# Performance work log

Hardware: AMD Instinct MI355X
Metric: run time of the kernel (lower is better)

The kernel has to match this reference:

```python
"""Hybrid autoregressive decoder trunk: one inference step for a prompt group and a sample group that share the same weights.

Per layer (DEPTH layers; one here):
  ada = SiLU(c) @ w_ada + b_ada -> (shift, scale, gate), each (batch, D_MODEL)
  h   = RMSNorm(x) * (1 + scale) + shift
  ONE combined projection h @ w_in, whose columns are split into
     q/k/v for 3 dilated-attention head groups, the attention SiLU gate path,
     the mLSTM input x_m, the mLSTM SiLU gate path, the mLSTM output gate, the mLSTM
     input/forget gate pre-activations, and the two per-channel merge gates.
  Branch A: LongNet dilated sliding-window attention. Groups (window, dilation) =
     (128,1), (512,4), (2048,16), 8 heads x 64 each. A query at t attends to t, t-d, ..., t-window
     (129 keys, gathered by stride), with a T5 relative-position bias (32 log buckets,
     one table shared by all layers). The group outputs for head h are summed with weights
     softmax_g(logsumexp_g), i.e. proportional to each group's softmax denominator.
     The result is multiplied by SiLU(z_att) and projected 512 -> D_MODEL.
  Branch B: mLSTM (xLSTM). x_m -> causal depthwise conv (width 4) -> SiLU, giving q and k through
     per-head block-diagonal maps; v = x_m. Gates: exponential input gate, sigmoid forget gate,
     running-max stabiliser. Computed in chunkwise-parallel form, which is exact per token.
     The cell output is head-normed and sigmoid-o-gated, a learnable skip of the conv output is
     added, the sum is multiplied by SiLU(z_m), and projected 1024 -> D_MODEL.
  merged = sigmoid(g_att) * A + sigmoid(g_m) * B
  x     += gate * (merged @ w_out)
Final RMSNorm.

Inputs:
  x_prompt (BATCH,SEQ,D_MODEL)          x_sample (DEC_BATCH,DEC_SEQ,D_MODEL)
  cache_kv_w{128,512,2048}              (DEPTH,DEC_BATCH,min(W,PAST_LEN),2,8,64)
                                        last-W-positions K/V window buffers
  state_conv (DEPTH,DEC_BATCH,3,1024)   state_C (DEPTH,DEC_BATCH,4,256,128)
  state_n (DEPTH,DEC_BATCH,4,128)       state_m (DEPTH,DEC_BATCH,4)
  c_prompt (BATCH,D_MODEL)              c_sample (DEC_BATCH,D_MODEL)
  followed by the weights.

Returns the tuple:
  (y_prompt (BATCH,SEQ,D), y_sample (DEC_BATCH,DEC_SEQ,D),
   kv128_p (DEPTH,BATCH,min(128,SEQ),2,8,64),    kv128_s (DEPTH,DEC_BATCH,min(128,PAST_LEN),2,8,64),
   kv512_p (DEPTH,BATCH,min(512,SEQ),2,8,64),    kv512_s (DEPTH,DEC_BATCH,min(512,PAST_LEN),2,8,64),
   kv2048_p (DEPTH,BATCH,min(2048,SEQ),2,8,64),  kv2048_s (DEPTH,DEC_BATCH,min(2048,PAST_LEN),2,8,64),
   conv_p (DEPTH,BATCH,3,1024),                  conv_s (DEPTH,DEC_BATCH,3,1024),
   C_p (DEPTH,BATCH,4,256,128),                  C_s (DEPTH,DEC_BATCH,4,256,128),
   n_p (DEPTH,BATCH,4,128),                      n_s (DEPTH,DEC_BATCH,4,128),
   m_p (DEPTH,BATCH,4),                          m_s (DEPTH,DEC_BATCH,4))
"""
import jax, jax.numpy as jnp
from jax import lax
import numpy as np

D_MODEL = 1024
BATCH = 2
SEQ = 8192
DEPTH = 1
DEC_BATCH = 32
DEC_SEQ = 8
PAST_LEN = 16384

ATT_GROUPS = ((128, 1), (512, 4), (2048, 16))
N_GROUPS = 3
ATT_HEADS = 8
ATT_HEAD_DIM = 64
ATT_WIDTH = ATT_HEADS * ATT_HEAD_DIM
WIN_STEPS = 128
ATT_SCALE = ATT_HEAD_DIM ** -0.5
N_BUCKETS = 32
MAX_DISTANCE = 2048
N_BIAS_HEADS = N_GROUPS * ATT_HEADS
M_HEADS = 4
M_WIDTH = D_MODEL
M_V_DIM = M_WIDTH // M_HEADS
M_QK_DIM = M_V_DIM // 2
CONV_WIDTH = 4
M_CHUNK = 64
EPS = 1e-6
PROJ_SIZES = (N_GROUPS * ATT_WIDTH, N_GROUPS * ATT_WIDTH, N_GROUPS * ATT_WIDTH, ATT_WIDTH,
              M_WIDTH, M_WIDTH, M_WIDTH, M_HEADS, M_HEADS, D_MODEL, D_MODEL)
PROJ_WIDTH = sum(PROJ_SIZES)


def _t5_bucket(dist):
    n = np.asarray(dist).astype(np.int64)
    max_exact = N_BUCKETS // 2
    nf = np.maximum(n, 1).astype(np.float32)
    large = max_exact + (np.log(nf / max_exact) / np.log(np.float32(MAX_DISTANCE / max_exact))
                         * (N_BUCKETS - max_exact)).astype(np.int64)
    large = np.minimum(large, N_BUCKETS - 1)
    return np.where(n < max_exact, n, large).astype(np.int32)


def _rmsnorm(x, gain):
    x32 = x.astype(jnp.float32)
    return x32 * lax.rsqrt(jnp.mean(x32 * x32, -1, keepdims=True) + EPS) * gain


def _head_norm(h, weight):
    mu = jnp.mean(h, -1, keepdims=True)
    hc = h - mu
    hn = hc * lax.rsqrt(jnp.mean(hc * hc, -1, keepdims=True) + EPS)
    B, S = h.shape[:2]
    return hn.reshape(B, S, -1) * weight


def _dilated_prompt(q, k, v, tbl, d):
    """q,k,v (B,S,H,E); tbl (N_BUCKETS,H). Position p = u*d + r: for each residue r the dilated
    window is a contiguous band of WIN_STEPS+1 along u, swept in banded blocks of WIN_STEPS."""
    f32 = jnp.float32
    B, S, H, E = q.shape
    U = S // d
    nb = -(-U // WIN_STEPS)
    Up = nb * WIN_STEPS

    def res(t):
        t = t.astype(f32).reshape(B, U, d, H, E)
        return jnp.pad(t, ((0, 0), (0, Up - U), (0, 0), (0, 0), (0, 0)))

    def band(t):
        tp = jnp.pad(res(t), ((0, 0), (WIN_STEPS, 0), (0, 0), (0, 0), (0, 0)))
        prev = tp[:, :Up].reshape(B, nb, WIN_STEPS, d, H, E)
        cur = tp[:, WIN_STEPS:].reshape(B, nb, WIN_STEPS, d, H, E)
        return jnp.concatenate([prev, cur], axis=2)

    qr = res(q).reshape(B, nb, WIN_STEPS, d, H, E)
    kb, vb = band(k), band(v)
    qi = np.arange(WIN_STEPS)[:, None]
    kj = np.arange(2 * WIN_STEPS)[None, :]
    dist = qi - kj + WIN_STEPS
    in_band = (dist >= 0) & (dist <= WIN_STEPS)
    bucket = _t5_bucket(np.clip(dist, 0, WIN_STEPS) * d)
    bias = jnp.transpose(tbl[bucket], (2, 0, 1)).astype(f32)
    key_u = np.arange(nb)[:, None] * WIN_STEPS - WIN_STEPS + kj
    mask = in_band[None] & (key_u >= 0)[:, None, :]
    logits = jnp.einsum('bnqrhe,bnkrhe->bnrhqk', qr, kb) * ATT_SCALE + bias
    logits = jnp.where(mask[None, :, None, None], logits, -jnp.inf)
    mx = jnp.max(logits, -1, keepdims=True)
    p = jnp.exp(logits - mx)
    s = jnp.sum(p, -1)
    o = jnp.einsum('bnrhqk,bnkrhe->bnqrhe', p, vb) / jnp.transpose(s, (0, 1, 4, 2, 3))[..., None]
    lse = jnp.transpose(mx[..., 0] + jnp.log(s), (0, 1, 4, 2, 3))
    o = o.reshape(B, Up, d, H, E)[:, :U].reshape(B, S, H, E)
    lse = lse.reshape(B, Up, d, H)[:, :U].reshape(B, S, H)
    return o, lse


def _dilated_sample(q, k, v, buf, tbl, d):
    """q,k,v (DB,T,H,E) at positions P..P+T-1; buf (DB,Lb,2,H,E) holds positions P-Lb..P-1."""
    f32 = jnp.float32
    DB, T, H, E = q.shape
    Lb = buf.shape[1]
    kc = jnp.concatenate([buf[:, :, 0].astype(f32), k.astype(f32)], axis=1)
    vc = jnp.concatenate([buf[:, :, 1].astype(f32), v.astype(f32)], axis=1)
    J = WIN_STEPS + 1
    idx = Lb + np.arange(T)[:, None] - d * np.arange(J)[None, :]
    valid = idx >= 0
    idx_c = np.maximum(idx, 0)
    kg = kc[:, idx_c]
    vg = vc[:, idx_c]
    bias = jnp.transpose(tbl[_t5_bucket(d * np.arange(J))], (1, 0)).astype(f32)
    logits = jnp.einsum('bthe,btjhe->bhtj', q.astype(f32), kg) * ATT_SCALE + bias[None, :, None, :]
    logits = jnp.where(valid[None, None], logits, -jnp.inf)
    mx = jnp.max(logits, -1, keepdims=True)
    p = jnp.exp(logits - mx)
    s = jnp.sum(p, -1)
    o = jnp.einsum('bhtj,btjhe->bthe', p, vg) / jnp.transpose(s, (0, 2, 1))[..., None]
    lse = jnp.transpose(mx[..., 0] + jnp.log(s), (0, 2, 1))
    new_buf = jnp.concatenate([buf.astype(f32), jnp.stack([k.astype(f32), v.astype(f32)], axis=2)], axis=1)[:, T:]
    return o, lse, new_buf


def _mlstm(q, k, v, i_pre, f_pre, C0, n0, m0, chunk):
    """Stabilised mLSTM, chunkwise-parallel and exact per token.
    q,k (B,S,NH,DK); v (B,S,NH,DV); i_pre,f_pre (B,S,NH); C0 (B,NH,DV,DK); n0 (B,NH,DK); m0 (B,NH)."""
    f32 = jnp.float32
    B, S, NH, DK = q.shape
    DV = v.shape[-1]
    nc = S // chunk
    q = q.astype(f32) * (DK ** -0.5)
    logf = jax.nn.log_sigmoid(f_pre.astype(f32))

    def blocks(t):
        return jnp.swapaxes(t.astype(f32).reshape((B, nc, chunk) + t.shape[2:]), 0, 1).swapaxes(2, 3)

    xs = (blocks(q), blocks(k), blocks(v), blocks(i_pre), blocks(logf))
    causal = np.tril(np.ones((chunk, chunk), dtype=bool))

    def step(carry, inp):
        C, n, m = carry
        qc, kc, vc, ic, lfc = inp
        b = jnp.cumsum(lfc, axis=-1)
        Dm = jnp.where(causal, b[..., :, None] - b[..., None, :] + ic[..., None, :], -jnp.inf)
        inter = b + m[..., None]
        m_t = jnp.maximum(jnp.max(Dm, -1), inter)
        w_intra = jnp.exp(Dm - m_t[..., None])
        w_inter = jnp.exp(inter - m_t)
        sc = jnp.einsum('bhtk,bhsk->bhts', qc, kc) * w_intra
        num = jnp.einsum('bhts,bhsv->bhtv', sc, vc) + w_inter[..., None] * jnp.einsum('bhvk,bhtk->bhtv', C, qc)
        den = jnp.sum(sc, -1) + w_inter * jnp.einsum('bhk,bhtk->bht', n, qc)
        h = num / jnp.maximum(jnp.abs(den), jnp.exp(-m_t))[..., None]
        bL = b[..., -1]
        g = bL[..., None] - b + ic
        m_new = jnp.maximum(bL + m, jnp.max(g, -1))
        wk = jnp.exp(g - m_new[..., None])
        wC = jnp.exp(bL + m - m_new)
        C = wC[..., None, None] * C + jnp.einsum('bhs,bhsv,bhsk->bhvk', wk, vc, kc)
        n = wC[..., None] * n + jnp.einsum('bhs,bhsk->bhk', wk, kc)
        return (C, n, m_new), h

    (C, n, m), hs = lax.scan(step, (C0.astype(f32), n0.astype(f32), m0.astype(f32)), xs)
    h = jnp.transpose(hs, (1, 0, 3, 2, 4)).reshape(B, S, NH, DV)
    return h, C, n, m


def _layer(x, c, lp, rel_table, conv_prev, C0, n0, m0, kv_bufs, chunk):
    (norm_gain, w_ada, b_ada, w_in, b_if, conv_w, conv_b, w_mq, w_mk,
     m_norm, m_skip, w_pa, w_pm, w_out) = lp
    f32 = jnp.float32
    B, S, _ = x.shape
    ada = jax.nn.silu(c.astype(f32)) @ w_ada + b_ada
    shift, scale, gate = jnp.split(ada, 3, axis=-1)
    h = _rmsnorm(x, norm_gain) * (1.0 + scale[:, None]) + shift[:, None]
    proj = h @ w_in
    offs = [int(o) for o in np.cumsum(PROJ_SIZES)[:-1]]
    q_a, k_a, v_a, z_a, x_m, z_m, o_m, i_pre, f_pre, g_a, g_m = jnp.split(proj, offs, axis=-1)
    grp = (B, S, N_GROUPS, ATT_HEADS, ATT_HEAD_DIM)
    q_a, k_a, v_a = q_a.reshape(grp), k_a.reshape(grp), v_a.reshape(grp)

    outs, lses, new_bufs = [], [], []
    for g, (win, dil) in enumerate(ATT_GROUPS):
        tbl = rel_table[:, g * ATT_HEADS:(g + 1) * ATT_HEADS]
        if kv_bufs is None:
            o, lse = _dilated_prompt(q_a[:, :, g], k_a[:, :, g], v_a[:, :, g], tbl, dil)
            keep = min(win, S)
            buf = jnp.stack([k_a[:, S - keep:, g], v_a[:, S - keep:, g]], axis=2)
        else:
            o, lse, buf = _dilated_sample(q_a[:, :, g], k_a[:, :, g], v_a[:, :, g], kv_bufs[g], tbl, dil)
        outs.append(o)
        lses.append(lse)
        new_bufs.append(buf)
    alpha = jax.nn.softmax(jnp.stack(lses, 0), axis=0)
    o_att = jnp.sum(alpha[..., None] * jnp.stack(outs, 0), axis=0).reshape(B, S, ATT_WIDTH)
    a_branch = (o_att * jax.nn.silu(z_a)) @ w_pa

    conv_in = jnp.concatenate([conv_prev.astype(f32), x_m], axis=1)
    conv = conv_b + sum(conv_w[j] * conv_in[:, j:j + S] for j in range(CONV_WIDTH))
    c_act = jax.nn.silu(conv)
    new_conv = conv_in[:, S:]
    ch = c_act.reshape(B, S, M_HEADS, M_V_DIM)
    mq = jnp.einsum('bshe,hed->bshd', ch, w_mq)
    mk = jnp.einsum('bshe,hed->bshd', ch, w_mk)
    mv = x_m.reshape(B, S, M_HEADS, M_V_DIM)
    hcell, C, n, m = _mlstm(mq, mk, mv, i_pre + b_if[:M_HEADS], f_pre + b_if[M_HEADS:], C0, n0, m0, chunk)
    m_out = (jax.nn.sigmoid(o_m) * _head_norm(hcell, m_norm) + m_skip * c_act) * jax.nn.silu(z_m)
    m_branch = m_out @ w_pm

    merged = jax.nn.sigmoid(g_a) * a_branch + jax.nn.sigmoid(g_m) * m_branch
    y = x + gate[:, None] * (merged @ w_out)
    return y, new_bufs, new_conv, C, n, m


def setup_inputs(seed: int = 0) -> dict:
    key = jax.random.key(seed)
    ks = jax.random.split(key, 32)
    f32 = jnp.float32

    def nrm(k, shape, s):
        return jax.random.normal(k, shape, f32) * s

    lb = [min(w, PAST_LEN) for w, _ in ATT_GROUPS]
    kv_shape = lambda L: (DEPTH, DEC_BATCH, L, 2, ATT_HEADS, ATT_HEAD_DIM)
    b_i = nrm(ks[26], (DEPTH, M_HEADS), 0.1)
    b_f = 3.0 + jnp.linspace(0.0, 3.0, M_HEADS, dtype=f32)[None] + nrm(ks[27], (DEPTH, M_HEADS), 0.1)
    return {
        "x_prompt": nrm(ks[0], (BATCH, SEQ, D_MODEL), 1.0),
        "x_sample": nrm(ks[1], (DEC_BATCH, DEC_SEQ, D_MODEL), 1.0),
        "cache_kv_w128": nrm(ks[2], kv_shape(lb[0]), 1.0),
        "cache_kv_w512": nrm(ks[3], kv_shape(lb[1]), 1.0),
        "cache_kv_w2048": nrm(ks[4], kv_shape(lb[2]), 1.0),
        "state_conv": nrm(ks[5], (DEPTH, DEC_BATCH, CONV_WIDTH - 1, M_WIDTH), 1.0),
        "state_C": nrm(ks[6], (DEPTH, DEC_BATCH, M_HEADS, M_V_DIM, M_QK_DIM), 1.0),
        "state_n": nrm(ks[7], (DEPTH, DEC_BATCH, M_HEADS, M_QK_DIM), 1.0),
        "state_m": nrm(ks[8], (DEPTH, DEC_BATCH, M_HEADS), 0.5),
        "c_prompt": nrm(ks[9], (BATCH, D_MODEL), 1.0),
        "c_sample": nrm(ks[10], (DEC_BATCH, D_MODEL), 1.0),
        "rel_table": nrm(ks[11], (N_BUCKETS, N_BIAS_HEADS), 0.5),
        "norm_gain": 1.0 + nrm(ks[12], (DEPTH, D_MODEL), 0.1),
        "w_ada": nrm(ks[13], (DEPTH, D_MODEL, 3 * D_MODEL), 0.3 * D_MODEL ** -0.5),
        "b_ada": nrm(ks[14], (DEPTH, 3 * D_MODEL), 0.02),
        "w_in": nrm(ks[15], (DEPTH, D_MODEL, PROJ_WIDTH), D_MODEL ** -0.5),
        "b_if": jnp.concatenate([b_i, b_f], axis=-1),
        "conv_w": nrm(ks[16], (DEPTH, CONV_WIDTH, M_WIDTH), CONV_WIDTH ** -0.5),
        "conv_b": nrm(ks[17], (DEPTH, M_WIDTH), 0.02),
        "w_mq": nrm(ks[18], (DEPTH, M_HEADS, M_V_DIM, M_QK_DIM), M_V_DIM ** -0.5),
        "w_mk": nrm(ks[19], (DEPTH, M_HEADS, M_V_DIM, M_QK_DIM), M_V_DIM ** -0.5),
        "m_norm": 1.0 + nrm(ks[20], (DEPTH, M_WIDTH), 0.1),
        "m_skip": 1.0 + nrm(ks[21], (DEPTH, M_WIDTH), 0.1),
        "w_pa": nrm(ks[22], (DEPTH, ATT_WIDTH, D_MODEL), ATT_WIDTH ** -0.5),
        "w_pm": nrm(ks[23], (DEPTH, M_WIDTH, D_MODEL), M_WIDTH ** -0.5),
        "w_out": nrm(ks[24], (DEPTH, D_MODEL, D_MODEL), D_MODEL ** -0.5),
        "final_gain": 1.0 + nrm(ks[25], (D_MODEL,), 0.1),
    }


def reference(x_prompt, x_sample, cache_kv_w128, cache_kv_w512, cache_kv_w2048, state_conv, state_C,
              state_n, state_m, c_prompt, c_sample, rel_table, norm_gain, w_ada, b_ada, w_in, b_if,
              conv_w, conv_b, w_mq, w_mk, m_norm, m_skip, w_pa, w_pm, w_out, final_gain):
    f32 = jnp.float32
    B, S = x_prompt.shape[:2]
    T = x_sample.shape[1]
    names = ('kv128', 'kv512', 'kv2048', 'conv', 'C', 'n', 'm')
    new_p = {nm: [] for nm in names}
    new_s = {nm: [] for nm in names}
    xp, xs = x_prompt, x_sample
    for l in range(DEPTH):
        lp = (norm_gain[l], w_ada[l], b_ada[l], w_in[l], b_if[l], conv_w[l], conv_b[l], w_mq[l], w_mk[l],
              m_norm[l], m_skip[l], w_pa[l], w_pm[l], w_out[l])
        xp, bufs, cv, C, n, m = _layer(
            xp, c_prompt, lp, rel_table,
            jnp.zeros((B, CONV_WIDTH - 1, M_WIDTH), f32),
            jnp.zeros((B, M_HEADS, M_V_DIM, M_QK_DIM), f32),
            jnp.zeros((B, M_HEADS, M_QK_DIM), f32),
            jnp.zeros((B, M_HEADS), f32),
            None, min(M_CHUNK, S))
        for nm, val in zip(names, (bufs[0], bufs[1], bufs[2], cv, C, n, m)):
            new_p[nm].append(val)
        xs, bufs, cv, C, n, m = _layer(
            xs, c_sample, lp, rel_table, state_conv[l], state_C[l], state_n[l], state_m[l],
            (cache_kv_w128[l], cache_kv_w512[l], cache_kv_w2048[l]), T)
        for nm, val in zip(names, (bufs[0], bufs[1], bufs[2], cv, C, n, m)):
            new_s[nm].append(val)
    sp = {nm: jnp.stack(v, 0) for nm, v in new_p.items()}
    ss = {nm: jnp.stack(v, 0) for nm, v in new_s.items()}
    y_prompt = _rmsnorm(xp, final_gain).astype(x_prompt.dtype)
    y_sample = _rmsnorm(xs, final_gain).astype(x_sample.dtype)
    return (y_prompt, y_sample, sp['kv128'], ss['kv128'], sp['kv512'], ss['kv512'], sp['kv2048'], ss['kv2048'],
            sp['conv'], ss['conv'], sp['C'], ss['C'], sp['n'], ss['n'], sp['m'], ss['m'])
```

## Files before the change

### kernel.hip

```cpp
#include <hip/hip_runtime.h>
#include <cstdio>
#include <cstdint>
namespace pg8 {
#define PG8_LAS __attribute__((address_space(3)))
typedef unsigned short bf16_t;
typedef short bf16x8 __attribute__((ext_vector_type(8)));
typedef float f32x4 __attribute__((ext_vector_type(4)));
typedef unsigned u32x4 __attribute__((ext_vector_type(4)));
constexpr int BM = 256, BK = 64, HALF = 128, HTB = HALF * BK * 2  , STAGE_BYTES = 8 * HTB, NXCD = 8, WGM = 8;

__host__ __device__ __forceinline__ int lds_byte(int r, int c) { const int st = (r >> 4) * 2 + (c >> 5), rr = r & 15, cc = c & 31, ob = rr * 64 + cc * 2; return st * 1024 + (ob ^ (((ob >> 9) & 1) << 5)); }
__host__ __device__ __forceinline__ void stage_rc(int b, int& R, int& C) { const int st = b / 1024, sb = b % 1024, swz = sb ^ (((sb >> 9) & 1) << 5); R = (st >> 1) * 16 + swz / 64; C = (st & 1) * 32 + (swz % 64) / 2; }
__host__ __device__ __forceinline__ int perm32(int rho) { const int n = rho >> 4, i = rho & 15; return 8 * (i >> 2) + 4 * n + (i & 3); }

struct Unit { int pm, pn; };
struct Gemm { const bf16_t* A; const bf16_t* Bt; int M, N, K, lda, a_pn_off; };

struct StaticOrder {
    int nM, nN, nwg, G, c;
    __host__ __device__ void init(int M, int N, int G_, int c_) { nM = M / BM; nN = N / BM; nwg = nM * nN; G = G_; c = c_; }
    __host__ __device__ bool next(int i, Unit& u) const {
        const long L = (long)i * G + c; if (L >= nwg) return false;
        int wgid = (int)L; { const int q = nwg / NXCD, r = nwg % NXCD, xcd = wgid % NXCD, off = wgid / NXCD; wgid = (xcd < r ? xcd * (q + 1) : r * (q + 1) + (xcd - r) * q) + off; }
        const int nig = WGM * nN, gid = wgid / nig, fm = gid * WGM, gsz = (nM - fm) < WGM ? (nM - fm) : WGM;
        u.pm = fm + ((wgid % nig) % gsz); u.pn = (wgid % nig) / gsz; return true;
    }
    __device__ __forceinline__ void a_ready(const Unit&) const {}
    __device__ __forceinline__ void done(const Unit&) const {}
};

typedef float cvt_f32x2_t __attribute__((ext_vector_type(2))); typedef __bf16 cvt_bf16x2_t __attribute__((ext_vector_type(2)));
__device__ __forceinline__ unsigned cvt_pk_bf16(float lo, float hi) { cvt_f32x2_t v = {lo, hi}; cvt_bf16x2_t b = __builtin_convertvector(v, cvt_bf16x2_t); return __builtin_bit_cast(unsigned, b); }
template <class Epi, class Sched, bool ALIGN_EPI = false, bool SP2 = false>
__device__ __forceinline__ void gemm_phase(PG8_LAS unsigned char* lds, const Gemm g, const Sched& S, const Epi& E) {
    const int tid = threadIdx.x, wid = __builtin_amdgcn_readfirstlane(tid >> 6), lane = tid & 63, wr = wid >> 2, wc = wid & 3, fr = lane & 15, fq = lane >> 4;
    const int K = g.K, nt = K / BK;
    unsigned voffA[2], voffB[2];
#pragma unroll
    for (int i = 0; i < 2; ++i) { int R, C; stage_rc(tid * 16 + i * 8192, R, C); const int Rb = Epi::PERM ? ((R & ~31) + perm32(R & 31)) : R;
        voffA[i] = (unsigned)(R * g.lda + C) * 2u; voffB[i] = (unsigned)(Rb * K + C) * 2u; }
    const size_t kstep = (size_t)(BK * 2);
    const size_t hstepA = (size_t)HALF * g.lda * 2, hstepB = (size_t)HALF * K * 2;
    const size_t tstepA = 2 * hstepA, tstepB = 2 * hstepB;
    const size_t apn = (size_t)g.a_pn_off * 2;
    const unsigned ldsw = (unsigned)wid * 1024u;
    const int aoff = lds_byte(wr * 64 + fr, fq * 8), boff = lds_byte(wc * 32 + fr, fq * 8);
#define PG8_SA(b, h) (((b) * 2 + (h)) * HTB)
#define PG8_SB(b, h) ((4 + (b) * 2 + (h)) * HTB)
#define PG8_STAGE(bufoff, gbase, voff) do { _Pragma("unroll") for (int _i = 0; _i < 2; ++_i) \
        __builtin_amdgcn_global_load_lds((const unsigned*)((const char*)(gbase) + (voff)[_i]), (PG8_LAS unsigned*)(lds + (bufoff) + ldsw + _i * 8192), 16, 0, 0); } while (0)
#define PG8_LDA(dst, b, h) do { _Pragma("unroll") for (int m = 0; m < 4; ++m) _Pragma("unroll") for (int k = 0; k < 2; ++k) dst[m][k] = *(const PG8_LAS bf16x8*)(lds + PG8_SA(b, h) + aoff + m * 2048 + k * 1024); } while (0)
#define PG8_LDB(dst, b, h) do { _Pragma("unroll") for (int n = 0; n < 2; ++n) _Pragma("unroll") for (int k = 0; k < 2; ++k) dst[n][k] = *(const PG8_LAS bf16x8*)(lds + PG8_SB(b, h) + boff + n * 2048 + k * 1024); } while (0)
#define PG8_MMA(ai, bj, At, Bt) do { __builtin_amdgcn_s_setprio(1); _Pragma("unroll") for (int m = 0; m < 4; ++m) _Pragma("unroll") for (int n = 0; n < 2; ++n) _Pragma("unroll") for (int k = 0; k < 2; ++k) \
        acc[ai][bj][m][n] = __builtin_amdgcn_mfma_f32_16x16x32_bf16(Bt[n][k], At[m][k], acc[ai][bj][m][n], 0, 0, 0); __builtin_amdgcn_s_setprio(0); } while (0)
#define PG8_WAIT_V(n) asm volatile("s_waitcnt vmcnt(" #n ")" ::: "memory")
#define PG8_WAIT_L(n) asm volatile("s_waitcnt lgkmcnt(" #n ")" ::: "memory")
#define PG8_BAR __builtin_amdgcn_s_barrier()
#define PG8_SCHED __builtin_amdgcn_sched_barrier(0)
    Unit cur, nxt; int ui = 0;
    if (!S.next(0, cur)) return;
    f32x4 acc[2][2][4][2];
#pragma unroll
    for (int a = 0; a < 2; ++a)
#pragma unroll
        for (int b = 0; b < 2; ++b)
#pragma unroll
            for (int m = 0; m < 4; ++m)
#pragma unroll
                for (int n = 0; n < 2; ++n) acc[a][b][m][n] = (f32x4){0.f, 0.f, 0.f, 0.f};
    bf16x8 At[4][2], B0[2][2], B1[2][2];
    const char* cA = (const char*)g.A + (size_t)cur.pm * tstepA + (size_t)cur.pn * apn; const char* cB = (const char*)g.Bt + (size_t)cur.pn * tstepB;
    S.a_ready(cur);
    if constexpr (SP2) {
        PG8_STAGE(PG8_SB(0, 0), cB, voffB); PG8_STAGE(PG8_SB(0, 1), cB + hstepB, voffB); PG8_STAGE(PG8_SA(0, 0), cA, voffA); PG8_STAGE(PG8_SA(0, 1), cA + hstepA, voffA);
        if (wr == 1) PG8_BAR;
        PG8_WAIT_V(2); PG8_BAR;
        PG8_STAGE(PG8_SB(1, 0), cB + kstep, voffB); PG8_STAGE(PG8_SA(1, 0), cA + kstep, voffA); PG8_STAGE(PG8_SB(1, 1), cB + hstepB + kstep, voffB);
        PG8_WAIT_V(6); PG8_BAR;
    } else {
        PG8_STAGE(PG8_SB(0, 0), cB, voffB); PG8_STAGE(PG8_SA(0, 0), cA, voffA); PG8_STAGE(PG8_SB(0, 1), cB + hstepB, voffB); PG8_STAGE(PG8_SA(0, 1), cA + hstepA, voffA);
        if (wr == 1) PG8_BAR;
        PG8_WAIT_V(4); PG8_BAR;
        PG8_STAGE(PG8_SB(1, 0), cB + kstep, voffB); PG8_STAGE(PG8_SA(1, 0), cA + kstep, voffA); PG8_STAGE(PG8_SB(1, 1), cB + hstepB + kstep, voffB);
        PG8_WAIT_V(6); PG8_BAR;
    }
    for (;;) {
        const bool has_next = S.next(ui + 1, nxt);
        const char* nA = has_next ? (const char*)g.A + (size_t)nxt.pm * tstepA + (size_t)nxt.pn * apn : cA; const char* nB = has_next ? (const char*)g.Bt + (size_t)nxt.pn * tstepB : cB;
#pragma nounroll
        for (int t = 0; t < nt; t += 2) {
            const bool last = (t == nt - 2);
            const char* a1 = cA + (size_t)(t + 1) * kstep;
            const char* a2 = last ? nA : cA + (size_t)(t + 2) * kstep; const char* b2 = last ? nB : cB + (size_t)(t + 2) * kstep;
            const char* a3 = a2 + kstep; const char* b3 = b2 + kstep;
            if (last && has_next) S.a_ready(nxt);
            if constexpr (SP2) {
            PG8_LDB(B0, 0, 0); PG8_LDB(B1, 0, 1); PG8_SCHED; PG8_LDA(At, 0, 0); PG8_STAGE(PG8_SA(1, 1), a1 + hstepA, voffA);
            PG8_WAIT_V(8); PG8_WAIT_L(0); PG8_BAR; PG8_MMA(0, 0, At, B0); PG8_MMA(0, 1, At, B1); PG8_BAR; PG8_SCHED;
            PG8_LDA(At, 0, 1); PG8_STAGE(PG8_SB(0, 0), b2, voffB); PG8_STAGE(PG8_SB(0, 1), b2 + hstepB, voffB); PG8_STAGE(PG8_SA(0, 0), a2, voffA);
            PG8_WAIT_V(8); PG8_WAIT_L(0); PG8_BAR; PG8_MMA(1, 0, At, B0); PG8_MMA(1, 1, At, B1); PG8_BAR; PG8_SCHED;
            PG8_LDB(B0, 1, 0); PG8_LDB(B1, 1, 1); PG8_SCHED; PG8_LDA(At, 1, 0); PG8_STAGE(PG8_SA(0, 1), a2 + hstepA, voffA);
            PG8_WAIT_V(8); PG8_WAIT_L(0); PG8_BAR; PG8_MMA(0, 0, At, B0); PG8_MMA(0, 1, At, B1); PG8_BAR; PG8_SCHED;
            PG8_LDA(At, 1, 1); PG8_STAGE(PG8_SB(1, 0), b3, voffB); PG8_STAGE(PG8_SB(1, 1), b3 + hstepB, voffB); PG8_STAGE(PG8_SA(1, 0), a3, voffA);
            PG8_WAIT_V(8); PG8_WAIT_L(0); PG8_BAR; PG8_MMA(1, 0, At, B0); PG8_MMA(1, 1, At, B1); PG8_BAR; PG8_SCHED;
            } else {
            PG8_LDB(B0, 0, 0); PG8_SCHED; PG8_LDA(At, 0, 0); PG8_STAGE(PG8_SA(1, 1), a1 + hstepA, voffA);
            PG8_WAIT_L(8); PG8_BAR; PG8_WAIT_L(0); PG8_MMA(0, 0, At, B0); PG8_BAR; PG8_SCHED;
            PG8_LDB(B1, 0, 1); PG8_STAGE(PG8_SB(0, 0), b2, voffB);
            PG8_BAR; PG8_WAIT_L(0); PG8_MMA(0, 1, At, B1); PG8_BAR;
            PG8_LDA(At, 0, 1); PG8_STAGE(PG8_SA(0, 0), a2, voffA);
            PG8_BAR; PG8_WAIT_L(0); PG8_MMA(1, 0, At, B0); PG8_BAR; PG8_SCHED;
            PG8_STAGE(PG8_SB(0, 1), b2 + hstepB, voffB);
            PG8_WAIT_V(6); PG8_BAR; PG8_MMA(1, 1, At, B1); PG8_BAR;
            PG8_LDB(B0, 1, 0); PG8_SCHED; PG8_LDA(At, 1, 0); PG8_STAGE(PG8_SA(0, 1), a2 + hstepA, voffA);
            PG8_WAIT_L(8); PG8_BAR; PG8_WAIT_L(0); PG8_MMA(0, 0, At, B0); PG8_BAR; PG8_SCHED;
            PG8_LDB(B1, 1, 1); PG8_STAGE(PG8_SB(1, 0), b3, voffB);
            PG8_BAR; PG8_WAIT_L(0); PG8_MMA(0, 1, At, B1); PG8_BAR;
            PG8_LDA(At, 1, 1); PG8_STAGE(PG8_SA(1, 0), a3, voffA);
            PG8_BAR; PG8_WAIT_L(0); PG8_MMA(1, 0, At, B0); PG8_BAR; PG8_SCHED;
            PG8_STAGE(PG8_SB(1, 1), b3 + hstepB, voffB);
            PG8_WAIT_V(6); PG8_BAR; PG8_MMA(1, 1, At, B1); PG8_BAR;
            }
        }
        if constexpr (ALIGN_EPI) { if (wr == 0) PG8_BAR; }
        if constexpr (!Epi::AFTER_DRAIN) { E(acc, cur, wr, wc, fr, fq); S.done(cur); }
        if (!has_next) break;
#pragma unroll
        for (int a = 0; a < 2; ++a)
#pragma unroll
            for (int b = 0; b < 2; ++b)
#pragma unroll
                for (int m = 0; m < 4; ++m)
#pragma unroll
                    for (int n = 0; n < 2; ++n) acc[a][b][m][n] = (f32x4){0.f, 0.f, 0.f, 0.f};
        cur = nxt; cA = nA; cB = nB; ++ui;
        if constexpr (ALIGN_EPI) { if (wr == 1) PG8_BAR; }
    }
    PG8_WAIT_V(0);
    if constexpr (!ALIGN_EPI) { if (wr == 0) PG8_BAR; }
    PG8_BAR;
    if constexpr (Epi::AFTER_DRAIN) { E.fused(acc, cur, wr, wc, fr, fq, lds, wid, lane); S.done(cur); }
#undef PG8_SA
#undef PG8_SB
#undef PG8_STAGE
#undef PG8_LDA
#undef PG8_LDB
#undef PG8_MMA
#undef PG8_WAIT_V
#undef PG8_WAIT_L
#undef PG8_BAR
#undef PG8_SCHED
}
}

constexpr int DMODEL = 1024;
constexpr int NBP = 2, SEQ = 8192, MP = NBP * SEQ;
constexpr int DBS = 32, TS = 8, MS = DBS * TS;
constexpr int M = MP + MS;
constexpr int PROJ_W = 10248, NREG = 10240;
constexpr int NBATCH = NBP + DBS;
constexpr float EPS = 1e-6f;
enum { I_XP = 0, I_XS, I_KV128, I_KV512, I_KV2048, I_SCONV, I_SC, I_SN, I_SM, I_CP, I_CS, I_REL, I_NG, I_WADA, I_BADA, I_WIN, I_BIF,
       I_CONVW, I_CONVB, I_WMQ, I_WMK, I_MNORM, I_MSKIP, I_WPA, I_WPM, I_WOUT, I_FG, N_IN };
constexpr size_t O_YP = 0;
constexpr size_t O_YS = O_YP + (size_t)MP * 1024;
constexpr size_t O_KV128P = O_YS + (size_t)MS * 1024;
constexpr size_t O_KV128S = O_KV128P + (size_t)NBP * 128 * 1024;
constexpr size_t O_KV512P = O_KV128S + (size_t)DBS * 128 * 1024;
constexpr size_t O_KV512S = O_KV512P + (size_t)NBP * 512 * 1024;
constexpr size_t O_KV2048P = O_KV512S + (size_t)DBS * 512 * 1024;
constexpr size_t O_KV2048S = O_KV2048P + (size_t)NBP * 2048 * 1024;
constexpr size_t O_CONVP = O_KV2048S + (size_t)DBS * 2048 * 1024;
constexpr size_t O_CONVS = O_CONVP + (size_t)NBP * 3 * 1024;
constexpr size_t O_CSTP = O_CONVS + (size_t)DBS * 3 * 1024;
constexpr size_t O_CSTS = O_CSTP + (size_t)NBP * 4 * 256 * 128;
constexpr size_t O_NP = O_CSTS + (size_t)DBS * 4 * 256 * 128;
constexpr size_t O_NS = O_NP + (size_t)NBP * 4 * 128;
constexpr size_t O_MP = O_NS + (size_t)DBS * 4 * 128;
constexpr size_t O_MS = O_MP + (size_t)NBP * 4;
constexpr size_t O_END = O_MS + (size_t)DBS * 4;

constexpr size_t wsal(size_t x) { return (x + 65535) & ~(size_t)65535; }
constexpr size_t WS_CTL = 0, CTL_ZERO_BYTES = 1u << 20;
constexpr size_t WS_WIN = wsal(WS_CTL + CTL_ZERO_BYTES);
constexpr size_t WS_WQK = wsal(WS_WIN + (size_t)NREG * 1024 * 2);
constexpr size_t WS_WPA = wsal(WS_WQK + (size_t)1024 * 256 * 2);
constexpr size_t WS_WPM = wsal(WS_WPA + (size_t)1024 * 512 * 2);
constexpr size_t WS_WOUT = wsal(WS_WPM + (size_t)1024 * 1024 * 2);
constexpr size_t WS_ADAP = wsal(WS_WOUT + (size_t)1024 * 1024 * 2);
constexpr size_t WS_GATE = wsal(WS_ADAP + (size_t)4 * NBATCH * 3072 * 4);
constexpr size_t WS_GATES = wsal(WS_GATE + (size_t)NBATCH * 1024 * 4);
constexpr size_t WS_HN = wsal(WS_GATES + (size_t)M * 8 * 4);
constexpr size_t WS_QKV = wsal(WS_HN + (size_t)M * 1024 * 2);
constexpr size_t WS_ZA = wsal(WS_QKV + (size_t)M * 4608 * 2);
constexpr size_t WS_XM = wsal(WS_ZA + (size_t)M * 512 * 2);
constexpr size_t WS_ZM = wsal(WS_XM + (size_t)M * 1024 * 2);
constexpr size_t WS_OM = wsal(WS_ZM + (size_t)M * 1024 * 2);
constexpr size_t WS_GA = wsal(WS_OM + (size_t)M * 1024 * 2);
constexpr size_t WS_GM = wsal(WS_GA + (size_t)M * 1024 * 2);
constexpr size_t WS_CACT = wsal(WS_GM + (size_t)M * 1024 * 2);
constexpr size_t WS_QM = wsal(WS_CACT + (size_t)M * 1024 * 2);
constexpr size_t WS_KM = wsal(WS_QM + (size_t)M * 512 * 2);
constexpr size_t WS_OG = wsal(WS_KM + (size_t)M * 512 * 2);
constexpr size_t WS_LSE = wsal(WS_OG + (size_t)M * 1536 * 2);
constexpr size_t WS_A3 = wsal(WS_LSE + (size_t)M * 24 * 4);
constexpr size_t WS_A4 = wsal(WS_A3 + (size_t)M * 512 * 2);
constexpr size_t WS_PA = wsal(WS_A4 + (size_t)M * 1024 * 2);
constexpr size_t WS_MRG = wsal(WS_PA + (size_t)M * 1024 * 2);
constexpr int NCH = 64, LCH = 128, NUNIT = NBP * 4 * NCH;
constexpr size_t WS_DCP = wsal(WS_MRG + (size_t)M * 1024 * 2);
constexpr size_t WS_DNP = wsal(WS_DCP + (size_t)NUNIT * 32768 * 2);
constexpr size_t WS_CHST = wsal(WS_DNP + (size_t)NUNIT * 128 * 4);
constexpr size_t WS_CPREV = wsal(WS_CHST + (size_t)NUNIT * 2 * 4);
constexpr size_t WS_NPREV = wsal(WS_CPREV + (size_t)NUNIT * 32768 * 2);
constexpr size_t WS_MPREV = wsal(WS_NPREV + (size_t)NUNIT * 128 * 4);
constexpr size_t WS_SSQ = wsal(WS_MPREV + (size_t)NUNIT * 4);
constexpr size_t WS_END = wsal(WS_SSQ + (size_t)M * 16 * 4);
constexpr int CW_BAR = 4096;

constexpr int RING_BYTES = 131072, LDSCTL_OFF = RING_BYTES, MISC_OFF = LDSCTL_OFF + 320, LDS_BYTES = 147456;
constexpr int NWAVES = 8, NTHREADS = 512;

#define GAS __attribute__((address_space(1)))
#define LAS __attribute__((address_space(3)))
typedef unsigned short bf16;
typedef unsigned v4u __attribute__((ext_vector_type(4)));
typedef unsigned v2u __attribute__((ext_vector_type(2)));
typedef float f32x4 __attribute__((ext_vector_type(4)));
typedef float f32x16 __attribute__((ext_vector_type(16)));
typedef short bf16x8 __attribute__((ext_vector_type(8)));
typedef short s16x4 __attribute__((ext_vector_type(4)));
typedef GAS unsigned gu32;
#define RLX_AGENT __ATOMIC_RELAXED, __HIP_MEMORY_SCOPE_AGENT
#define LDS_WAIT() asm volatile("s_waitcnt lgkmcnt(0)" ::: "memory")
#define VM_WAIT() asm volatile("s_waitcnt vmcnt(0)" ::: "memory")
__device__ __forceinline__ unsigned f2bf(float f) { unsigned u = __builtin_bit_cast(unsigned, f); return (u + 0x7fffu + ((u >> 16) & 1u)) >> 16; }
__device__ __forceinline__ unsigned pk2(float lo, float hi) { return f2bf(lo) | (f2bf(hi) << 16); }
__device__ __forceinline__ float bflo(unsigned w) { return __builtin_bit_cast(float, w << 16); }
__device__ __forceinline__ float bfhi(unsigned w) { return __builtin_bit_cast(float, w & 0xffff0000u); }
__device__ __forceinline__ float bf1(bf16 h) { return __builtin_bit_cast(float, (unsigned)h << 16); }
__device__ __forceinline__ float fast_rcp(float x) { return __builtin_amdgcn_rcpf(x); }
__device__ __forceinline__ float sigmoidf_(float x) { return fast_rcp(1.f + __expf(-x)); }
__device__ __forceinline__ float siluf_(float x) { return x * sigmoidf_(x); }
__device__ __forceinline__ float logsigmoidf_(float x) { return fminf(x, 0.f) - log1pf(__expf(-fabsf(x))); }
__device__ __forceinline__ float wave_sum(float v) {
#pragma unroll
    for (int o = 1; o < 64; o <<= 1) v += __shfl_xor(v, o);
    return v;
}
__device__ __forceinline__ float wave_max(float v) {
#pragma unroll
    for (int o = 1; o < 64; o <<= 1) v = fmaxf(v, __shfl_xor(v, o));
    return v;
}
#define XB_TMO      128
#define XB_XCNT(j)  (256  + 64 * (j))
#define XB_XSUB(j)  (1280 + 64 * (j))
#define XB_XGEN(j)  (2304 + 64 * (j))
#define XB_TOP      3328
#define XB_TOPGEN   3392
#define XCD_BAR_WORDS 3456
#define XB_SPIN_CAP (1u << 18)

__device__ __forceinline__ unsigned xb_ld(unsigned* p)              { return __hip_atomic_load(p, __ATOMIC_RELAXED, __HIP_MEMORY_SCOPE_AGENT); }
__device__ __forceinline__ unsigned xb_add(unsigned* p, unsigned v) { return __hip_atomic_fetch_add(p, v, __ATOMIC_RELAXED, __HIP_MEMORY_SCOPE_AGENT); }
__device__ __forceinline__ unsigned xb_xcc_id() { return (unsigned)__builtin_amdgcn_s_getreg((3 << 11) | 20) & 0xFu; }
#define XB_SPIN(cond, bar) do { unsigned _sp = 0; while (cond) { __builtin_amdgcn_s_sleep(1); \
    if ((++_sp & 255u) == 0u) { if (xb_ld(&(bar)[XB_TMO])) break; if (_sp > XB_SPIN_CAP) { atomicAdd(&(bar)[XB_TMO], 1u); break; } } } } while (0)

struct XcdBarrier {
    unsigned* bar; unsigned x;
    volatile LAS unsigned* st;
};

__device__ __forceinline__ XcdBarrier xcd_barrier_post(unsigned* bar, volatile LAS unsigned* st) {
    XcdBarrier b; b.bar = bar; b.x = xb_xcc_id(); b.st = st;
    if (threadIdx.x == 0) (void)xb_add(&bar[XB_XCNT(b.x)], 1u);
    return b;
}
__device__ __forceinline__ void xcd_barrier_complete(unsigned* bar, unsigned x, unsigned& nloc, unsigned& nx) {
    const unsigned G = gridDim.x * gridDim.y * gridDim.z;
    unsigned sum, cnt, mine, sp = 0u;
    for (;;) {
        sum = 0u; cnt = 0u; mine = 0u;
#pragma unroll
        for (unsigned j = 0; j < 16; ++j) { const unsigned c = xb_ld(&bar[XB_XCNT(j)]); sum += c; cnt += (c > 0u) ? 1u : 0u; mine = (j == x) ? c : mine; }
        if (sum == G) break;
        __builtin_amdgcn_s_sleep(1);
        if ((++sp & 255u) == 0u) { if (xb_ld(&bar[XB_TMO])) break; if (sp > XB_SPIN_CAP) { atomicAdd(&bar[XB_TMO], 1u); break; } }
    }
    nloc = mine > 0u ? mine : 1u; nx = cnt > 0u ? cnt : 1u;
}

__device__ __forceinline__ void xcd_barrier(const XcdBarrier& b) {
    asm volatile("s_waitcnt vmcnt(0)" ::: "memory");
    __syncthreads();
    if (threadIdx.x == 0) {
        unsigned* bar = b.bar;
        __builtin_amdgcn_s_waitcnt(0);
        unsigned nloc = b.st[0], nx = b.st[1];
        if (nloc == 0u) { xcd_barrier_complete(bar, b.x, nloc, nx); b.st[0] = nloc; b.st[1] = nx; }
        const unsigned old = xb_add(&bar[XB_XSUB(b.x)], 1u);
        const unsigned gen = old / nloc;
        if (old + 1u == (gen + 1u) * nloc) {
            __builtin_amdgcn_fence(__ATOMIC_RELEASE, "agent");
            asm volatile("s_waitcnt vmcnt(0)" ::: "memory");
            const unsigned og = xb_add(&bar[XB_TOP], 1u);
            const unsigned tg = og / nx;
            if (og + 1u == (tg + 1u) * nx) xb_add(&bar[XB_TOPGEN], 1u);
            else XB_SPIN(xb_ld(&bar[XB_TOPGEN]) == tg, bar);
            __builtin_amdgcn_fence(__ATOMIC_ACQUIRE, "agent");
            xb_add(&bar[XB_XGEN(b.x)], 1u);
            asm volatile("s_waitcnt vmcnt(0)" ::: "memory");
        } else {
            XB_SPIN(xb_ld(&bar[XB_XGEN(b.x)]) == gen, bar);
            __builtin_amdgcn_fence(__ATOMIC_ACQUIRE, "agent");
            asm volatile("s_waitcnt vmcnt(0)" ::: "memory");
        }
    }
    __syncthreads();
}

struct Args { const float* in[N_IN]; float* out; unsigned char* ws; int ph_lo, ph_hi; };
struct Frame {
    LAS unsigned char* lds;
    volatile LAS unsigned* MISC;
    gu32* ctl;
    int tid, lane, wave, vcu, G;
};

__device__ __forceinline__ void transpose_item(const float* W, int ldw, int c0, int k0, bf16* WT, int ldt, int r0, float s, LAS float* scr, int lane) {
#pragma unroll 8
    for (int i = 0; i < 32; ++i) { const int kk = 2 * i + (lane >> 5); scr[kk * 33 + (lane & 31)] = W[(size_t)(k0 + kk) * ldw + c0 + (lane & 31)]; }
    LDS_WAIT(); asm volatile("" ::: "memory");
    const int c = lane & 7;
#pragma unroll
    for (int j = 0; j < 4; ++j) { const int n = (lane >> 3) + 8 * j; const LAS float* p = scr + (8 * c) * 33 + n;
        v4u o; o.x = pk2(p[0 * 33] * s, p[1 * 33] * s); o.y = pk2(p[2 * 33] * s, p[3 * 33] * s); o.z = pk2(p[4 * 33] * s, p[5 * 33] * s); o.w = pk2(p[6 * 33] * s, p[7 * 33] * s);
        *(GAS v4u*)(WT + (size_t)(r0 + n) * ldt + k0 + 8 * c) = o; }
    LDS_WAIT(); asm volatile("" ::: "memory");
}
__device__ __forceinline__ void ada_item(const Args& a, Frame& F, int item) {
    const int nt = item % 48, ks = item / 48, n0 = nt * 64, k0 = ks * 256;
    LAS float* sc = (LAS float*)F.lds;
    LAS float* red = sc + 34 * 256;
    for (int i = F.tid; i < 34 * 256; i += NTHREADS) { const int b = i >> 8, k = i & 255;
        const float c = (b < 2) ? a.in[I_CP][b * 1024 + k0 + k] : a.in[I_CS][(b - 2) * 1024 + k0 + k];
        sc[i] = siluf_(c); }
    __syncthreads();
    const int cl = F.tid & 63, kg = F.tid >> 6;
    float acc[34];
#pragma unroll
    for (int b = 0; b < 34; ++b) acc[b] = 0.f;
    const float* w = a.in[I_WADA] + (size_t)(k0 + kg * 32) * 3072 + n0 + cl;
    for (int kk = 0; kk < 32; kk += 4) {
        const float w0 = w[(size_t)(kk + 0) * 3072], w1 = w[(size_t)(kk + 1) * 3072], w2 = w[(size_t)(kk + 2) * 3072], w3 = w[(size_t)(kk + 3) * 3072];
#pragma unroll
        for (int b = 0; b < 34; ++b) { const f32x4 s = *(const LAS f32x4*)(sc + b * 256 + kg * 32 + kk); acc[b] += s.x * w0 + s.y * w1 + s.z * w2 + s.w * w3; }
    }
#pragma unroll
    for (int b = 0; b < 34; ++b) red[(kg * 34 + b) * 64 + cl] = acc[b];
    __syncthreads();
    float* adap = (float*)(a.ws + WS_ADAP);
    for (int i = F.tid; i < 34 * 64; i += NTHREADS) { const int b = i >> 6, c = i & 63; float s = 0.f;
#pragma unroll
        for (int g = 0; g < 8; ++g) s += red[(g * 34 + b) * 64 + c];
        adap[(size_t)(ks * 34 + b) * 3072 + n0 + c] = s; }
    __syncthreads();
}
constexpr int CP_ROWS0 = DBS * 120, CP_ROWS1 = DBS * 504, CP_ROWS2 = DBS * 2040, CP_ROWS = CP_ROWS0 + CP_ROWS1 + CP_ROWS2;
__device__ __forceinline__ void p0_prologue(const Args& a, Frame& F) {
    if (F.vcu < 192) ada_item(a, F, F.vcu);
    LAS float* scr = (LAS float*)(F.lds + F.wave * 16384);
    const int gw = F.vcu * NWAVES + F.wave, NGW = F.G * NWAVES;
    constexpr int I_IN = 16 * 320, I_QK = 128, I_PA = 8 * 32, I_PM = 16 * 32, I_OUT = 16 * 32, NITEMS = I_IN + I_QK + I_PA + I_PM + I_OUT;
    for (int it = gw; it < NITEMS; it += NGW) {
        int r = it;
        if (r < I_IN) { const int kb = r / 320, nb = r % 320; const int c0 = 32 * nb + (32 * nb >= 8192 ? 8 : 0);
            transpose_item(a.in[I_WIN], PROJ_W, c0, 64 * kb, (bf16*)(a.ws + WS_WIN), 1024, 32 * nb, 1.f, scr, F.lane); continue; } r -= I_IN;
        if (r < I_QK) { const int isk = r >> 6, hd = (r >> 4) & 3, kb = (r >> 2) & 3, nb = r & 3;
            transpose_item(a.in[isk ? I_WMK : I_WMQ] + (size_t)hd * 256 * 128, 128, 32 * nb, 64 * kb, (bf16*)(a.ws + WS_WQK), 256, hd * 256 + isk * 128 + 32 * nb, isk ? 1.f : 0.08838834764831845f, scr, F.lane); continue; } r -= I_QK;
        if (r < I_PA) { const int kb = r / 32, nb = r % 32; transpose_item(a.in[I_WPA], 1024, 32 * nb, 64 * kb, (bf16*)(a.ws + WS_WPA), 512, 32 * nb, 1.f, scr, F.lane); continue; } r -= I_PA;
        if (r < I_PM) { const int kb = r / 32, nb = r % 32; transpose_item(a.in[I_WPM], 1024, 32 * nb, 64 * kb, (bf16*)(a.ws + WS_WPM), 1024, 32 * nb, 1.f, scr, F.lane); continue; } r -= I_PM;
        { const int kb = r / 32, nb = r % 32; transpose_item(a.in[I_WOUT], 1024, 32 * nb, 64 * kb, (bf16*)(a.ws + WS_WOUT), 1024, 32 * nb, 1.f, scr, F.lane); }
    }
    for (int it = gw; it < CP_ROWS / 4; it += NGW) {
        int row = it * 4; const float* src; float* dst; int Lb, per;
        if (row < CP_ROWS0) { src = a.in[I_KV128]; dst = a.out + O_KV128S; Lb = 128; per = 120; }
        else if (row < CP_ROWS0 + CP_ROWS1) { row -= CP_ROWS0; src = a.in[I_KV512]; dst = a.out + O_KV512S; Lb = 512; per = 504; }
        else { row -= CP_ROWS0 + CP_ROWS1; src = a.in[I_KV2048]; dst = a.out + O_KV2048S; Lb = 2048; per = 2040; }
        const int b = row / per, j = row % per;
        const f32x4* s4 = (const f32x4*)(src + ((size_t)b * Lb + j + 8) * 1024) + F.lane; f32x4* d4 = (f32x4*)(dst + ((size_t)b * Lb + j) * 1024) + F.lane;
        f32x4 v[16];
#pragma unroll
        for (int q = 0; q < 16; ++q) v[q] = __builtin_nontemporal_load(s4 + 64 * q);
#pragma unroll
        for (int q = 0; q < 16; ++q) __builtin_nontemporal_store(v[q], d4 + 64 * q);
    }
}

__device__ __forceinline__ void p1_hprep(const Args& a, Frame& F) {
    LAS float* mod = (LAS float*)F.lds;
    LAS float* W8 = mod + 4096;
    const float* adap = (const float*)(a.ws + WS_ADAP); const float* bada = a.in[I_BADA];
    for (int i = F.tid; i < 4096; i += NTHREADS) { const int b = i >> 11, which = (i >> 10) & 1, e = i & 1023; const int n = (which == 0 ? 1024 : 0) + e;
        float s = bada[n];
#pragma unroll
        for (int ks = 0; ks < 4; ++ks) s += adap[(size_t)(ks * 34 + b) * 3072 + n];
        mod[i] = which == 0 ? 1.f + s : s; }
    for (int i = F.tid; i < 8192; i += NTHREADS) { const int e = i >> 3, c = i & 7; W8[i] = a.in[I_WIN][(size_t)e * PROJ_W + 8192 + c]; }
    float* gate = (float*)(a.ws + WS_GATE);
    for (int i = F.vcu * NTHREADS + F.tid; i < NBATCH * 1024; i += F.G * NTHREADS) { const int b = i >> 10, n = 2048 + (i & 1023); float s = bada[n];
#pragma unroll
        for (int ks = 0; ks < 4; ++ks) s += adap[(size_t)(ks * 34 + b) * 3072 + n];
        gate[i] = s; }
    __syncthreads();
    const int gw = F.vcu * NWAVES + F.wave, NGW = F.G * NWAVES;
    const float* ng = a.in[I_NG];
    bf16* HN = (bf16*)(a.ws + WS_HN); float* GT = (float*)(a.ws + WS_GATES);
    for (int r = gw; r < M; r += NGW) {
        const float* xrow = r < MP ? a.in[I_XP] + (size_t)r * 1024 : a.in[I_XS] + (size_t)(r - MP) * 1024;
        f32x4 v[4]; float ssq = 0.f;
#pragma unroll
        for (int j = 0; j < 4; ++j) { v[j] = ((const f32x4*)xrow)[64 * j + F.lane]; ssq += (v[j].x * v[j].x + v[j].y * v[j].y) + (v[j].z * v[j].z + v[j].w * v[j].w); }
        const float rstd = rsqrtf(wave_sum(ssq) * (1.f / 1024.f) + EPS);
        float g[8];
#pragma unroll
        for (int c = 0; c < 8; ++c) g[c] = 0.f;
#pragma unroll
        for (int j = 0; j < 4; ++j) {
            const int e = 4 * (64 * j + F.lane);
            const f32x4 gn = *(const f32x4*)(ng + e);
            f32x4 sc1, sh;
            if (r < MP) { const int b = r >> 13; sc1 = *(const LAS f32x4*)(mod + (b * 2 + 0) * 1024 + e); sh = *(const LAS f32x4*)(mod + (b * 2 + 1) * 1024 + e); }
            else { const int b = 2 + ((r - MP) >> 3); sc1 = *(const f32x4*)(bada + 1024 + e); sh = *(const f32x4*)(bada + e);
#pragma unroll
                for (int ks = 0; ks < 4; ++ks) { sc1 += *(const f32x4*)(adap + (size_t)(ks * 34 + b) * 3072 + 1024 + e); sh += *(const f32x4*)(adap + (size_t)(ks * 34 + b) * 3072 + e); }
                sc1 += 1.f; }
            const f32x4 h = v[j] * rstd * gn * sc1 + sh;
            v2u o; o.x = pk2(h.x, h.y); o.y = pk2(h.z, h.w);
            *(v2u*)(HN + (size_t)r * 1024 + e) = o;
#pragma unroll
            for (int q = 0; q < 4; ++q) { const f32x4 w0 = *(const LAS f32x4*)(W8 + (e + q) * 8), w1 = *(const LAS f32x4*)(W8 + (e + q) * 8 + 4); const float hq = h[q];
                g[0] += hq * w0.x; g[1] += hq * w0.y; g[2] += hq * w0.z; g[3] += hq * w0.w; g[4] += hq * w1.x; g[5] += hq * w1.y; g[6] += hq * w1.z; g[7] += hq * w1.w; }
        }
#pragma unroll
        for (int c = 0; c < 8; ++c) g[c] = wave_sum(g[c]);
        if (F.lane == 0) { *(f32x4*)(GT + (size_t)r * 8) = (f32x4){g[0], g[1], g[2], g[3]}; *(f32x4*)(GT + (size_t)r * 8 + 4) = (f32x4){g[4], g[5], g[6], g[7]}; }
    }
}

struct EpiG1 {
    static constexpr bool PERM = true, AFTER_DRAIN = false;
    unsigned char* ws; float* out;
    template <int ACT> __device__ __forceinline__ void store(const pg8::f32x4 (&acc)[2][2][4][2], bf16* dst, int ldc, int row0, int col0) const {
#pragma unroll
        for (int ai = 0; ai < 2; ++ai)
#pragma unroll
            for (int m = 0; m < 4; ++m) { bf16* rowp = dst + (size_t)(row0 + ai * 128 + m * 16) * ldc + col0;
#pragma unroll
                for (int bj = 0; bj < 2; ++bj) { pg8::f32x4 v0 = acc[ai][bj][m][0], v1 = acc[ai][bj][m][1];
                    if (ACT == 1) {
#pragma unroll
                        for (int q = 0; q < 4; ++q) { v0[q] = siluf_(v0[q]); v1[q] = siluf_(v1[q]); } }
                    if (ACT == 2) {
#pragma unroll
                        for (int q = 0; q < 4; ++q) { v0[q] = sigmoidf_(v0[q]); v1[q] = sigmoidf_(v1[q]); } }
                    v4u w; w.x = pg8::cvt_pk_bf16(v0[0], v0[1]); w.y = pg8::cvt_pk_bf16(v0[2], v0[3]); w.z = pg8::cvt_pk_bf16(v1[0], v1[1]); w.w = pg8::cvt_pk_bf16(v1[2], v1[3]);
                    *(v4u*)(rowp + bj * 128) = w; } }
    }
    __device__ __forceinline__ void operator()(const pg8::f32x4 (&acc)[2][2][4][2], const pg8::Unit& u, int wr, int wc, int fr, int fq) const {
        const int pn = u.pn, row0 = u.pm * 256 + wr * 64 + fr, cin = wc * 32 + 8 * fq;
        if (pn < 18) store<0>(acc, (bf16*)(ws + WS_QKV), 4608, row0, pn * 256 + cin);
        else if (pn < 20) store<1>(acc, (bf16*)(ws + WS_ZA), 512, row0, (pn - 18) * 256 + cin);
        else if (pn < 24) store<0>(acc, (bf16*)(ws + WS_XM), 1024, row0, (pn - 20) * 256 + cin);
        else if (pn < 28) store<1>(acc, (bf16*)(ws + WS_ZM), 1024, row0, (pn - 24) * 256 + cin);
        else if (pn < 32) store<2>(acc, (bf16*)(ws + WS_OM), 1024, row0, (pn - 28) * 256 + cin);
        else if (pn < 36) store<2>(acc, (bf16*)(ws + WS_GA), 1024, row0, (pn - 32) * 256 + cin);
        else store<2>(acc, (bf16*)(ws + WS_GM), 1024, row0, (pn - 36) * 256 + cin);
        if (pn >= 6 && pn < 18) {
            const int isv = (pn - 6) / 6, gi = ((pn - 6) % 6) >> 1, half = (pn - 6) & 1, keep = 128 << (2 * gi);
            const int t0 = (u.pm & 31) * 256;
            if (u.pm == 64 || t0 + 256 > SEQ - keep) {
                float* kvp = out + (gi == 0 ? O_KV128P : gi == 1 ? O_KV512P : O_KV2048P); float* kvs = out + (gi == 0 ? O_KV128S : gi == 1 ? O_KV512S : O_KV2048S);
                const int dcol = isv * 512 + half * 256 + cin;
#pragma unroll
                for (int ai = 0; ai < 2; ++ai)
#pragma unroll
                    for (int m = 0; m < 4; ++m) { const int r = row0 + ai * 128 + m * 16; float* drow = nullptr;
                        if (r < MP) { const int b = r >> 13, t = r & (SEQ - 1); if (t >= SEQ - keep) drow = kvp + ((size_t)b * keep + (t - (SEQ - keep))) * 1024; }
                        else { const int rs = r - MP, b = rs >> 3, t = rs & 7; drow = kvs + ((size_t)b * keep + (keep - 8 + t)) * 1024; }
                        if (drow) {
#pragma unroll
                            for (int bj = 0; bj < 2; ++bj) { *(pg8::f32x4*)(drow + dcol + bj * 128) = acc[ai][bj][m][0]; *(pg8::f32x4*)(drow + dcol + bj * 128 + 4) = acc[ai][bj][m][1]; } } }
            }
        }
        if (pn >= 20 && pn < 24 && (u.pm == 64 || (u.pm & 31) == 31)) {
            const int dcol = (pn - 20) * 256 + cin;
#pragma unroll
            for (int ai = 0; ai < 2; ++ai)
#pragma unroll
                for (int m = 0; m < 4; ++m) { const int r = row0 + ai * 128 + m * 16; float* drow = nullptr;
                    if (r < MP) { const int b = r >> 13, t = r & (SEQ - 1); if (t >= SEQ - 3) drow = out + O_CONVP + ((size_t)b * 3 + (t - (SEQ - 3))) * 1024; }
                    else { const int rs = r - MP, b = rs >> 3, t = rs & 7; if (t >= 5) drow = out + O_CONVS + ((size_t)b * 3 + (t - 5)) * 1024; }
                    if (drow) {
#pragma unroll
                        for (int bj = 0; bj < 2; ++bj) { *(pg8::f32x4*)(drow + dcol + bj * 128) = acc[ai][bj][m][0]; *(pg8::f32x4*)(drow + dcol + bj * 128 + 4) = acc[ai][bj][m][1]; } } }
        }
    }
};

__device__ __forceinline__ void conv_item(const Args& a, Frame& F, int item) {
    const bf16* XM = (const bf16*)(a.ws + WS_XM); bf16* CA = (bf16*)(a.ws + WS_CACT);
    const float* cw = a.in[I_CONVW]; const float* cb = a.in[I_CONVB]; const float* sconv = a.in[I_SCONV];
    const int cc = F.tid & 127, c0 = 8 * cc, rg = F.tid >> 7;
    float w[4][8], bias[8];
#pragma unroll
    for (int j = 0; j < 4; ++j) { const f32x4 x0 = *(const f32x4*)(cw + j * 1024 + c0), x1 = *(const f32x4*)(cw + j * 1024 + c0 + 4);
        w[j][0] = x0.x; w[j][1] = x0.y; w[j][2] = x0.z; w[j][3] = x0.w; w[j][4] = x1.x; w[j][5] = x1.y; w[j][6] = x1.z; w[j][7] = x1.w; }
    { const f32x4 x0 = *(const f32x4*)(cb + c0), x1 = *(const f32x4*)(cb + c0 + 4); bias[0] = x0.x; bias[1] = x0.y; bias[2] = x0.z; bias[3] = x0.w; bias[4] = x1.x; bias[5] = x1.y; bias[6] = x1.z; bias[7] = x1.w; }
    for (int i = 0; i < 16; ++i) {
        const int r = item * 64 + rg * 16 + i;
        int t, bs = 0; const bool samp = r >= MP;
        if (!samp) t = r & (SEQ - 1); else { t = (r - MP) & 7; bs = (r - MP) >> 3; }
        float acc[8];
#pragma unroll
        for (int q = 0; q < 8; ++q) acc[q] = bias[q];
#pragma unroll
        for (int j = 0; j < 4; ++j) {
            const int tp = t - 3 + j;
            float x[8];
            if (tp >= 0) { const v4u u = *(const v4u*)(XM + (size_t)(r - 3 + j) * 1024 + c0);
                x[0] = bflo(u.x); x[1] = bfhi(u.x); x[2] = bflo(u.y); x[3] = bfhi(u.y); x[4] = bflo(u.z); x[5] = bfhi(u.z); x[6] = bflo(u.w); x[7] = bfhi(u.w); }
            else if (samp) { const float* s = sconv + ((size_t)bs * 3 + (3 + tp)) * 1024 + c0; const f32x4 x0 = *(const f32x4*)s, x1 = *(const f32x4*)(s + 4);
                x[0] = x0.x; x[1] = x0.y; x[2] = x0.z; x[3] = x0.w; x[4] = x1.x; x[5] = x1.y; x[6] = x1.z; x[7] = x1.w; }
            else {
#pragma unroll
                for (int q = 0; q < 8; ++q) x[q] = 0.f; }
#pragma unroll
            for (int q = 0; q < 8; ++q) acc[q] += w[j][q] * x[q];
        }
        v4u o; o.x = pk2(siluf_(acc[0]), siluf_(acc[1])); o.y = pk2(siluf_(acc[2]), siluf_(acc[3])); o.z = pk2(siluf_(acc[4]), siluf_(acc[5])); o.w = pk2(siluf_(acc[6]), siluf_(acc[7]));
        *(v4u*)(CA + (size_t)r * 1024 + c0) = o;
    }
}

__device__ __forceinline__ int t5_bucket(int n) {
    if (n < 16) return n;
    int b = 16;
    b += (n >= 22) + (n >= 30) + (n >= 40) + (n >= 54) + (n >= 73) + (n >= 99) + (n >= 134) + (n >= 182) + (n >= 246) + (n >= 332) + (n >= 450) + (n >= 609) + (n >= 825) + (n >= 1117) + (n >= 1513);
    return b;
}

__device__ __forceinline__ void attn_valu_task(const Args& a, Frame& F, int row, int g, int h, LAS float* pscr) {
    const bf16* QKV = (const bf16*)(a.ws + WS_QKV);
    const int d = 1 << (2 * g), Lb = 128 << (2 * g);
    const bool samp = row >= MP;
    const int b = samp ? (row - MP) >> 3 : row >> 13, t = samp ? (row - MP) & 7 : row & (SEQ - 1);
    const float* cache = a.in[g == 0 ? I_KV128 : g == 1 ? I_KV512 : I_KV2048];
    const float* rel = a.in[I_REL];
    const int jj = F.lane >> 2, eq = F.lane & 3;
    float q[16];
    { const bf16* qp = QKV + (size_t)row * 4608 + g * 512 + h * 64 + 16 * eq; const v4u u0 = *(const v4u*)qp, u1 = *(const v4u*)(qp + 8);
      q[0] = bflo(u0.x); q[1] = bfhi(u0.x); q[2] = bflo(u0.y); q[3] = bfhi(u0.y); q[4] = bflo(u0.z); q[5] = bfhi(u0.z); q[6] = bflo(u0.w); q[7] = bfhi(u0.w);
      q[8] = bflo(u1.x); q[9] = bfhi(u1.x); q[10] = bflo(u1.y); q[11] = bfhi(u1.y); q[12] = bflo(u1.z); q[13] = bfhi(u1.z); q[14] = bflo(u1.w); q[15] = bfhi(u1.w); }
    float s[9]; float mx = -INFINITY;
#pragma unroll
    for (int it = 0; it < 9; ++it) {
        const int j = 16 * it + jj; float dot = 0.f; bool valid = j <= 128;
        const int p = (samp ? Lb + t : t) - d * j;
        valid = valid && p >= 0;
        if (valid) {
            if (samp && p < Lb) { const float* kp = cache + (((size_t)b * Lb + p) * 2 + 0) * 512 + h * 64 + 16 * eq;
#pragma unroll
                for (int c = 0; c < 4; ++c) { const f32x4 kv = *(const f32x4*)(kp + 4 * c); dot += q[4 * c] * kv.x + q[4 * c + 1] * kv.y + q[4 * c + 2] * kv.z + q[4 * c + 3] * kv.w; } }
            else { const int krow = samp ? MP + b * 8 + (p - Lb) : b * SEQ + p; const bf16* kp = QKV + (size_t)krow * 4608 + 1536 + g * 512 + h * 64 + 16 * eq; const v4u u0 = *(const v4u*)kp, u1 = *(const v4u*)(kp + 8);
                dot = q[0] * bflo(u0.x) + q[1] * bfhi(u0.x) + q[2] * bflo(u0.y) + q[3] * bfhi(u0.y) + q[4] * bflo(u0.z) + q[5] * bfhi(u0.z) + q[6] * bflo(u0.w) + q[7] * bfhi(u0.w)
                    + q[8] * bflo(u1.x) + q[9] * bfhi(u1.x) + q[10] * bflo(u1.y) + q[11] * bfhi(u1.y) + q[12] * bflo(u1.z) + q[13] * bfhi(u1.z) + q[14] * bflo(u1.w) + q[15] * bfhi(u1.w); }
        }
        dot += __shfl_xor(dot, 1); dot += __shfl_xor(dot, 2);
        const float bias = rel[t5_bucket(d * (j <= 128 ? j : 128)) * 24 + g * 8 + h];
        s[it] = valid ? dot * 0.125f + bias : -INFINITY;
        mx = fmaxf(mx, s[it]);
    }
    mx = wave_max(mx);
    float l = 0.f;
#pragma unroll
    for (int it = 0; it < 9; ++it) { const float p = __expf(s[it] - mx); s[it] = p; if (eq == 0) { l += p; const int j = 16 * it + jj; if (j <= 128) pscr[j] = p; } }
    l = wave_sum(l);
    LDS_WAIT(); asm volatile("" ::: "memory");
    float o = 0.f;
    const int jmax = samp ? 128 : min(128, t / d);
    for (int j = 0; j <= jmax; ++j) {
        const int p = (samp ? Lb + t : t) - d * j; float vv;
        if (samp && p < Lb) vv = cache[(((size_t)b * Lb + p) * 2 + 1) * 512 + h * 64 + F.lane];
        else { const int vrow = samp ? MP + b * 8 + (p - Lb) : b * SEQ + p; vv = bf1(QKV[(size_t)vrow * 4608 + 3072 + g * 512 + h * 64 + F.lane]); }
        o += pscr[j] * vv;
    }
    o *= fast_rcp(l);
    ((bf16*)(a.ws + WS_OG))[(size_t)row * 1536 + g * 512 + h * 64 + F.lane] = (bf16)f2bf(o);
    if (F.lane == 0) ((float*)(a.ws + WS_LSE))[(size_t)row * 24 + g * 8 + h] = mx + __logf(l);
    LDS_WAIT(); asm volatile("" ::: "memory");
}

constexpr int AT_K_OFF = 0, AT_KROW = 144, AT_V_OFF = 384 * AT_KROW, AT_VPLANE = 384 * 64, AT_TB_OFF = AT_V_OFF + 2 * AT_VPLANE, AT_LDS_END = AT_TB_OFF + 192 * 4;
static_assert(AT_LDS_END <= RING_BYTES, "attention LDS");
__device__ __forceinline__ int crow(int r, int hi) { return (r & 3) + 8 * (r >> 2) + 4 * hi; }
typedef short v4i16_t __attribute__((ext_vector_type(4)));
__device__ __forceinline__ s16x4 tr_read(const LAS unsigned char* p) { return __builtin_bit_cast(s16x4, __builtin_amdgcn_ds_read_tr16_b64_v4i16((LAS v4i16_t*)p)); }
__device__ __forceinline__ void attn_mfma_unit(const Args& a, Frame& F, int au) {
    const bf16* QKV = (const bf16*)(a.ws + WS_QKV);
    const int pr = au & 31, bgh = au >> 5, h = bgh & 7, bg = bgh >> 3, g = bg % 3, b = bg / 3;
    const int d = 1 << (2 * g), ppr = 32 >> (2 * g), np = pr & (ppr - 1), r = pr >> (5 - 2 * g);
    LAS unsigned char* Kl = F.lds + AT_K_OFF; LAS unsigned char* Vl = F.lds + AT_V_OFF; LAS float* tb = (LAS float*)(F.lds + AT_TB_OFF);
    const size_t colq = (size_t)g * 512 + h * 64;
    __syncthreads();
    for (int i = F.tid; i < 384 * 8; i += NTHREADS) {
        const int c = i >> 3, ch = i & 7, u = 256 * np - 128 + c;
        v4u kv = (v4u){0u, 0u, 0u, 0u}, vv = (v4u){0u, 0u, 0u, 0u};
        if (u >= 0) { const bf16* rp = QKV + ((size_t)b * SEQ + (size_t)u * d + r) * 4608 + colq + 8 * ch; kv = *(const v4u*)(rp + 1536); vv = *(const v4u*)(rp + 3072); }
        *(LAS v4u*)(Kl + c * AT_KROW + ch * 16) = kv;
        *(LAS v4u*)(Vl + (ch >> 2) * AT_VPLANE + c * 64 + (ch & 3) * 16) = vv;
    }
    if (F.tid < 192) { const int dist = 160 - F.tid; tb[F.tid] = (dist >= 0 && dist <= 128) ? a.in[I_REL][t5_bucket(dist * d) * 24 + g * 8 + h] * 1.4426950408889634f : -INFINITY; }
    __syncthreads();
    int l = F.lane; asm volatile("" : "+v"(l));
    const int w = F.wave, i = l & 31, hh = l >> 5;
    const size_t qrow = (size_t)b * SEQ + (size_t)(256 * np + 32 * w + i) * d + r;
    bf16x8 qf[4];
#pragma unroll
    for (int s = 0; s < 4; ++s) qf[s] = *(const bf16x8*)(QKV + qrow * 4608 + colq + 16 * s + 8 * hh);
    f32x16 st[5];
#pragma unroll
    for (int kt = 0; kt < 5; ++kt) {
        f32x16 acc = {0.f, 0.f, 0.f, 0.f, 0.f, 0.f, 0.f, 0.f, 0.f, 0.f, 0.f, 0.f, 0.f, 0.f, 0.f, 0.f};
#pragma unroll
        for (int s = 0; s < 4; ++s) { const bf16x8 kf = *(const LAS bf16x8*)(Kl + (32 * w + 32 * kt + i) * AT_KROW + (16 * s + 8 * hh) * 2); acc = __builtin_amdgcn_mfma_f32_32x32x16_bf16(kf, qf[s], acc, 0, 0, 0); }
        st[kt] = acc;
        __builtin_amdgcn_sched_barrier(0);
    }
    const float C2 = 0.125f * 1.4426950408889634f;
    const LAS float* tbl = tb + (32 - i + 4 * hh);
    float mx = -INFINITY;
#pragma unroll
    for (int kt = 0; kt < 5; ++kt) {
#pragma unroll
        for (int rg = 0; rg < 16; ++rg) { const float x = st[kt][rg] * C2 + tbl[32 * kt + (rg & 3) + 8 * (rg >> 2)]; st[kt][rg] = x; }
    }
    if (np == 0 && w < 4) {
        const int cmin = 128 - 32 * w - 4 * hh;
#pragma unroll
        for (int kt = 0; kt < 4; ++kt)
#pragma unroll
            for (int rg = 0; rg < 16; ++rg) if (32 * kt + (rg & 3) + 8 * (rg >> 2) < cmin) st[kt][rg] = -INFINITY;
    }
#pragma unroll
    for (int kt = 0; kt < 5; ++kt)
#pragma unroll
        for (int rg = 0; rg < 16; ++rg) mx = fmaxf(mx, st[kt][rg]);
    mx = fmaxf(mx, __shfl_xor(mx, 32));
    float lsum = 0.f;
#pragma unroll
    for (int kt = 0; kt < 5; ++kt)
#pragma unroll
        for (int rg = 0; rg < 16; ++rg) { const float p = __builtin_amdgcn_exp2f(st[kt][rg] - mx); st[kt][rg] = p; lsum += p; }
    lsum += __shfl_xor(lsum, 32);
    f32x16 oacc[2];
#pragma unroll
    for (int et = 0; et < 2; ++et) oacc[et] = (f32x16){0.f, 0.f, 0.f, 0.f, 0.f, 0.f, 0.f, 0.f, 0.f, 0.f, 0.f, 0.f, 0.f, 0.f, 0.f, 0.f};
    const int i16 = l & 15, qq = i16 >> 2, pp = i16 & 3, g1 = (l >> 4) & 1;
    const LAS unsigned char* vb = Vl + (32 * w + 4 * hh + qq) * 64 + (16 * g1 + 4 * pp) * 2;
#pragma unroll
    for (int kt = 0; kt < 5; ++kt)
#pragma unroll
        for (int s = 0; s < 2; ++s) {
            v4u pw; pw.x = pg8::cvt_pk_bf16(st[kt][8 * s + 0], st[kt][8 * s + 1]); pw.y = pg8::cvt_pk_bf16(st[kt][8 * s + 2], st[kt][8 * s + 3]);
            pw.z = pg8::cvt_pk_bf16(st[kt][8 * s + 4], st[kt][8 * s + 5]); pw.w = pg8::cvt_pk_bf16(st[kt][8 * s + 6], st[kt][8 * s + 7]);
            const bf16x8 pf = __builtin_bit_cast(bf16x8, pw);
#pragma unroll
            for (int et = 0; et < 2; ++et) {
                const s16x4 lo = tr_read(vb + et * AT_VPLANE + (32 * kt + 16 * s) * 64), hi = tr_read(vb + et * AT_VPLANE + (32 * kt + 16 * s) * 64 + 512);
                const bf16x8 vf = (bf16x8){lo[0], lo[1], lo[2], lo[3], hi[0], hi[1], hi[2], hi[3]};
                oacc[et] = __builtin_amdgcn_mfma_f32_32x32x16_bf16(vf, pf, oacc[et], 0, 0, 0);
            }
            __builtin_amdgcn_sched_barrier(0);
        }
    const float inv = fast_rcp(lsum);
    bf16* orow = (bf16*)(a.ws + WS_OG) + qrow * 1536 + colq;
#pragma unroll
    for (int et = 0; et < 2; ++et)
#pragma unroll
        for (int rg = 0; rg < 4; ++rg) { v2u o; o.x = pg8::cvt_pk_bf16(oacc[et][4 * rg] * inv, oacc[et][4 * rg + 1] * inv); o.y = pg8::cvt_pk_bf16(oacc[et][4 * rg + 2] * inv, oacc[et][4 * rg + 3] * inv);
            *(v2u*)(orow + 32 * et + 8 * rg + 4 * hh) = o; }
    if (hh == 0) ((float*)(a.ws + WS_LSE))[qrow * 24 + g * 8 + h] = (mx + __log2f(lsum)) * 0.6931471805599453f;
}

__device__ __forceinline__ void combine_rows(const Args& a, Frame& F) {
    const bf16* OG = (const bf16*)(a.ws + WS_OG); const float* LSE = (const float*)(a.ws + WS_LSE); const bf16* ZA = (const bf16*)(a.ws + WS_ZA); bf16* A3 = (bf16*)(a.ws + WS_A3);
    for (size_t i = (size_t)F.vcu * NTHREADS + F.tid; i < (size_t)M * 64; i += (size_t)F.G * NTHREADS) {
        const int row = (int)(i >> 6), ch = (int)(i & 63) * 8, h = ch >> 6;
        const float l0 = LSE[(size_t)row * 24 + h], l1 = LSE[(size_t)row * 24 + 8 + h], l2 = LSE[(size_t)row * 24 + 16 + h];
        const float mx = fmaxf(l0, fmaxf(l1, l2)); float a0 = __expf(l0 - mx), a1 = __expf(l1 - mx), a2 = __expf(l2 - mx); const float inv = fast_rcp(a0 + a1 + a2); a0 *= inv; a1 *= inv; a2 *= inv;
        const v4u o0 = *(const v4u*)(OG + (size_t)row * 1536 + ch), o1 = *(const v4u*)(OG + (size_t)row * 1536 + 512 + ch), o2 = *(const v4u*)(OG + (size_t)row * 1536 + 1024 + ch), z = *(const v4u*)(ZA + (size_t)row * 512 + ch);
        v4u r;
#pragma unroll
        for (int q = 0; q < 4; ++q) { const float lo = (a0 * bflo(o0[q]) + a1 * bflo(o1[q]) + a2 * bflo(o2[q])) * bflo(z[q]), hi = (a0 * bfhi(o0[q]) + a1 * bfhi(o1[q]) + a2 * bfhi(o2[q])) * bfhi(z[q]); r[q] = pk2(lo, hi); }
        *(v4u*)(A3 + (size_t)row * 512 + ch) = r;
    }
}

__device__ __forceinline__ void mlstm_recurrent_unit(const Args& a, Frame& F, int row0, int T, int hd, const float* C0, const float* n0, const float* m0p, float* Cout, float* nout, float* mout) {
    const bf16* QM = (const bf16*)(a.ws + WS_QM); const bf16* KM = (const bf16*)(a.ws + WS_KM); const bf16* XM = (const bf16*)(a.ws + WS_XM);
    const bf16* OM = (const bf16*)(a.ws + WS_OM); const bf16* ZM = (const bf16*)(a.ws + WS_ZM); const bf16* CA = (const bf16*)(a.ws + WS_CACT); bf16* A4 = (bf16*)(a.ws + WS_A4);
    const float* GT = (const float*)(a.ws + WS_GATES); const float* bif = a.in[I_BIF];
    LAS float* qs = (LAS float*)F.lds;
    LAS float* ks = qs + 16 * 128;
    LAS float* vs = ks + 16 * 128;
    LAS float* hs = vs + 16 * 256;
    LAS float* gs = hs + 16 * 256;
    const int v = F.tid >> 1, kh = F.tid & 1;
    float C[64], n[64]; float m;
    if (C0) {
#pragma unroll
        for (int c = 0; c < 16; ++c) { const f32x4 x = *(const f32x4*)(C0 + (size_t)v * 128 + 64 * kh + 4 * c); C[4 * c] = x.x; C[4 * c + 1] = x.y; C[4 * c + 2] = x.z; C[4 * c + 3] = x.w; }
#pragma unroll
        for (int c = 0; c < 16; ++c) { const f32x4 x = *(const f32x4*)(n0 + 64 * kh + 4 * c); n[4 * c] = x.x; n[4 * c + 1] = x.y; n[4 * c + 2] = x.z; n[4 * c + 3] = x.w; }
        m = *m0p;
    } else {
#pragma unroll
        for (int c = 0; c < 64; ++c) { C[c] = 0.f; n[c] = 0.f; }
        m = 0.f;
    }
    for (int tb = 0; tb < T; tb += 16) {
        const int nb = min(16, T - tb);
        __syncthreads();
        for (int i = F.tid; i < nb * 128; i += NTHREADS) { const int tt = i >> 7, k = i & 127; const size_t r = (size_t)(row0 + tb + tt);
            qs[tt * 128 + k] = bf1(QM[r * 512 + hd * 128 + k]); ks[tt * 128 + k] = bf1(KM[r * 512 + hd * 128 + k]); }
        for (int i = F.tid; i < nb * 256; i += NTHREADS) { const int tt = i >> 8, vv = i & 255; vs[tt * 256 + vv] = bf1(XM[(size_t)(row0 + tb + tt) * 1024 + hd * 256 + vv]); }
        if (F.tid < nb) { const size_t r = (size_t)(row0 + tb + F.tid); gs[2 * F.tid] = GT[r * 8 + hd] + bif[hd]; gs[2 * F.tid + 1] = logsigmoidf_(GT[r * 8 + 4 + hd] + bif[4 + hd]); }
        __syncthreads();
        for (int tt = 0; tt < nb; ++tt) {
            const float ig = gs[2 * tt], lf = gs[2 * tt + 1];
            const float mn = fmaxf(lf + m, ig), fw = __expf(lf + m - mn), iw = __expf(ig - mn); m = mn;
            const float vv = vs[tt * 256 + v] * iw;
            float num = 0.f, den = 0.f;
#pragma unroll
            for (int c = 0; c < 16; ++c) {
                const f32x4 kk = *(const LAS f32x4*)(ks + tt * 128 + 64 * kh + 4 * c), qq = *(const LAS f32x4*)(qs + tt * 128 + 64 * kh + 4 * c);
#pragma unroll
                for (int e = 0; e < 4; ++e) { C[4 * c + e] = fw * C[4 * c + e] + vv * kk[e]; n[4 * c + e] = fw * n[4 * c + e] + iw * kk[e]; num += C[4 * c + e] * qq[e]; den += n[4 * c + e] * qq[e]; }
            }
            num += __shfl_xor(num, 1); den += __shfl_xor(den, 1);
            const float hh = num / fmaxf(fabsf(den), __expf(-mn));
            if (kh == 0) hs[tt * 256 + v] = hh;
        }
        __syncthreads();
        for (int tt = F.wave; tt < nb; tt += NWAVES) {
            const f32x4 x = *(const LAS f32x4*)(hs + tt * 256 + 4 * F.lane);
            const float mu = wave_sum((x.x + x.y) + (x.z + x.w)) * (1.f / 256.f);
            const f32x4 dx = x - mu;
            const float var = wave_sum((dx.x * dx.x + dx.y * dx.y) + (dx.z * dx.z + dx.w * dx.w)) * (1.f / 256.f);
            const float rs = rsqrtf(var + EPS);
            const size_t r = (size_t)(row0 + tb + tt); const int ch = hd * 256 + 4 * F.lane;
            const v2u om = *(const v2u*)(OM + r * 1024 + ch), zm = *(const v2u*)(ZM + r * 1024 + ch), ca = *(const v2u*)(CA + r * 1024 + ch);
            const f32x4 mnw = *(const f32x4*)(a.in[I_MNORM] + ch), msk = *(const f32x4*)(a.in[I_MSKIP] + ch);
            const float o0 = (bflo(om.x) * (dx.x * rs) * mnw.x + msk.x * bflo(ca.x)) * bflo(zm.x), o1 = (bfhi(om.x) * (dx.y * rs) * mnw.y + msk.y * bfhi(ca.x)) * bfhi(zm.x);
            const float o2 = (bflo(om.y) * (dx.z * rs) * mnw.z + msk.z * bflo(ca.y)) * bflo(zm.y), o3 = (bfhi(om.y) * (dx.w * rs) * mnw.w + msk.w * bfhi(ca.y)) * bfhi(zm.y);
            v2u o; o.x = pk2(o0, o1); o.y = pk2(o2, o3);
            *(v2u*)(A4 + r * 1024 + ch) = o;
        }
    }
#pragma unroll
    for (int c = 0; c < 16; ++c) *(f32x4*)(Cout + (size_t)v * 128 + 64 * kh + 4 * c) = (f32x4){C[4 * c], C[4 * c + 1], C[4 * c + 2], C[4 * c + 3]};
    if (v == 0) {
#pragma unroll
        for (int c = 0; c < 16; ++c) *(f32x4*)(nout + 64 * kh + 4 * c) = (f32x4){n[4 * c], n[4 * c + 1], n[4 * c + 2], n[4 * c + 3]};
        if (kh == 0) *mout = m;
    }
    __syncthreads();
}

constexpr int ML_VP = 0, ML_PLANE = 128 * 64, ML_KP = 8 * ML_PLANE;
constexpr int ML_KROW = 272, ML_ARR = ML_KP + 128 * ML_KROW;
constexpr int ML_HROW = 528;
static_assert(ML_ARR + 6 * 512 + 2048 <= RING_BYTES && 128 * ML_HROW <= ML_ARR, "mLSTM LDS");

__device__ __forceinline__ void ml_gates(const Args& a, Frame& F, int row0, int hd, LAS float* as, LAS float* bs) {
    const float* GT = (const float*)(a.ws + WS_GATES); const float* bif = a.in[I_BIF];
    if (F.tid < 128) { const size_t r = (size_t)(row0 + F.tid); as[F.tid] = GT[r * 8 + hd] + bif[hd]; bs[F.tid] = logsigmoidf_(GT[r * 8 + 4 + hd] + bif[4 + hd]); }
    __syncthreads();
    if (F.tid == 0) { float run = 0.f;
        for (int s = 0; s < 128; ++s) { run += bs[s]; bs[s] = run; as[s] -= run; } }
    __syncthreads();
}

__device__ __forceinline__ void ml_dc_unit(const Args& a, Frame& F, int unit) {
    const int c = unit & 63, bh = unit >> 6, hd = bh & 3, b = bh >> 2, row0 = b * SEQ + c * 128;
    const bf16* XM = (const bf16*)(a.ws + WS_XM); const bf16* KM = (const bf16*)(a.ws + WS_KM);
    LAS float* as = (LAS float*)(F.lds + ML_ARR); LAS float* bs = as + 256; LAS float* wk = as + 384;
    __syncthreads();
    ml_gates(a, F, row0, hd, as, bs);
    float A = -INFINITY;
    for (int s = 0; s < 128; ++s) A = fmaxf(A, as[s]);
    if (F.tid < 128) wk[F.tid] = __expf(as[F.tid] - A);
    if (F.tid == 0) { float* ch = (float*)(a.ws + WS_CHST) + (size_t)unit * 2; ch[0] = bs[127]; ch[1] = A; }
    __syncthreads();
    for (int i = F.tid; i < 128 * 32; i += NTHREADS) { const int s = i >> 5, ch = i & 31; const float w = wk[s];
        const v4u u = *(const v4u*)(XM + (size_t)(row0 + s) * 1024 + hd * 256 + 8 * ch); v4u o;
#pragma unroll
        for (int q = 0; q < 4; ++q) o[q] = pk2(bflo(u[q]) * w, bfhi(u[q]) * w);
        *(LAS v4u*)(F.lds + ML_VP + (ch >> 2) * ML_PLANE + s * 64 + (ch & 3) * 16) = o; }
    for (int i = F.tid; i < 128 * 16; i += NTHREADS) { const int s = i >> 4, ch = i & 15;
        *(LAS v4u*)(F.lds + ML_KP + (ch >> 2) * ML_PLANE + s * 64 + (ch & 3) * 16) = *(const v4u*)(KM + (size_t)(row0 + s) * 512 + hd * 128 + 8 * ch); }
    __syncthreads();
    int l = F.lane; asm volatile("" : "+v"(l));
    const int w = F.wave, hh = l >> 5, i16 = l & 15, qq = i16 >> 2, pp = i16 & 3, g1 = (l >> 4) & 1;
    const LAS unsigned char* tb0 = F.lds + (8 * hh + qq) * 64 + (16 * g1 + 4 * pp) * 2;
    f32x16 acc[4];
#pragma unroll
    for (int kt = 0; kt < 4; ++kt) acc[kt] = (f32x16){0.f, 0.f, 0.f, 0.f, 0.f, 0.f, 0.f, 0.f, 0.f, 0.f, 0.f, 0.f, 0.f, 0.f, 0.f, 0.f};
#pragma unroll
    for (int ks = 0; ks < 8; ++ks) {
        const s16x4 blo = tr_read(tb0 + ML_VP + w * ML_PLANE + ks * 1024), bhi = tr_read(tb0 + ML_VP + w * ML_PLANE + ks * 1024 + 256);
        const bf16x8 vf = (bf16x8){blo[0], blo[1], blo[2], blo[3], bhi[0], bhi[1], bhi[2], bhi[3]};
#pragma unroll
        for (int kt = 0; kt < 4; ++kt) {
            const s16x4 alo = tr_read(tb0 + ML_KP + kt * ML_PLANE + ks * 1024), ahi = tr_read(tb0 + ML_KP + kt * ML_PLANE + ks * 1024 + 256);
            const bf16x8 kf = (bf16x8){alo[0], alo[1], alo[2], alo[3], ahi[0], ahi[1], ahi[2], ahi[3]};
            acc[kt] = __builtin_amdgcn_mfma_f32_32x32x16_bf16(kf, vf, acc[kt], 0, 0, 0);
        }
    }
    bf16* dcp = (bf16*)(a.ws + WS_DCP) + ((size_t)unit * 256 + 32 * w + (l & 31)) * 128;
#pragma unroll
    for (int kt = 0; kt < 4; ++kt)
#pragma unroll
        for (int rg = 0; rg < 4; ++rg) { v2u o; o.x = pg8::cvt_pk_bf16(acc[kt][4 * rg], acc[kt][4 * rg + 1]); o.y = pg8::cvt_pk_bf16(acc[kt][4 * rg + 2], acc[kt][4 * rg + 3]);
            *(v2u*)(dcp + 32 * kt + 8 * rg + 4 * hh) = o; }
    if (F.tid < 128) { const int k = F.tid; float s = 0.f; const LAS bf16* kp = (const LAS bf16*)(F.lds + ML_KP + (k >> 5) * ML_PLANE) + (k & 31);
        for (int t = 0; t < 128; ++t) s += wk[t] * bf1(kp[t * 32]);
        ((float*)(a.ws + WS_DNP))[(size_t)unit * 128 + k] = s; }
}

__device__ __forceinline__ void ml_cscan(const Args& a, Frame& F) {
    LAS float* wC = (LAS float*)F.lds; LAS float* f1 = wC + 64;
    const unsigned* DCP = (const unsigned*)(a.ws + WS_DCP); unsigned* CPV = (unsigned*)(a.ws + WS_CPREV);
    const float* CH = (const float*)(a.ws + WS_CHST);
    for (int blk = F.vcu; blk < 8 * 32; blk += F.G) {
        const int bh = blk >> 5, e2 = (blk & 31) * 512 + F.tid;
        __syncthreads();
        if (F.tid == 0) { float m = 0.f;
            for (int c = 0; c < 64; ++c) { const float bL = CH[(size_t)(bh * 64 + c) * 2], A = CH[(size_t)(bh * 64 + c) * 2 + 1], Ml = fmaxf(m, A);
                wC[c] = __expf(m - Ml); f1[c] = __expf(A - Ml);
                if ((blk & 31) == 0) ((float*)(a.ws + WS_MPREV))[bh * 64 + c] = m;
                m = bL + Ml; }
            if ((blk & 31) == 0) a.out[O_MP + bh] = m; }
        __syncthreads();
        float c0 = 0.f, c1 = 0.f;
#pragma unroll 8
        for (int c = 0; c < 64; ++c) { const size_t off = (size_t)(bh * 64 + c) * 16384 + e2;
            CPV[off] = pk2(c0, c1); const unsigned dd = DCP[off];
            c0 = wC[c] * c0 + f1[c] * bflo(dd); c1 = wC[c] * c1 + f1[c] * bfhi(dd); }
        *(float2*)(a.out + O_CSTP + (size_t)bh * 32768 + 2 * e2) = make_float2(c0, c1);
        if ((blk & 31) == 0 && F.tid < 128) { float n = 0.f; const float* DN = (const float*)(a.ws + WS_DNP); float* NP = (float*)(a.ws + WS_NPREV);
            for (int c = 0; c < 64; ++c) { NP[(size_t)(bh * 64 + c) * 128 + F.tid] = n; n = wC[c] * n + f1[c] * DN[(size_t)(bh * 64 + c) * 128 + F.tid]; }
            a.out[O_NP + bh * 128 + F.tid] = n; }
    }
}

__device__ __forceinline__ void ml_out_unit(const Args& a, Frame& F, int unit) {
    const int c = unit & 63, bh = unit >> 6, hd = bh & 3, b = bh >> 2, row0 = b * SEQ + c * 128;
    const bf16* XM = (const bf16*)(a.ws + WS_XM); const bf16* KM = (const bf16*)(a.ws + WS_KM); const bf16* QM = (const bf16*)(a.ws + WS_QM);
    LAS float* as = (LAS float*)(F.lds + ML_ARR); LAS float* Ms = as + 128; LAS float* bs = as + 256; LAS float* ns = as + 384; LAS float* stt = as + 512;
    __syncthreads();
    ml_gates(a, F, row0, hd, as, bs);
    const float mprev = ((const float*)(a.ws + WS_MPREV))[unit];
    if (F.tid == 0) { float cm = -INFINITY; for (int s = 0; s < 128; ++s) { cm = fmaxf(cm, as[s]); Ms[s] = fmaxf(cm, mprev); } }
    if (F.tid < 128) ns[F.tid] = ((const float*)(a.ws + WS_NPREV))[(size_t)unit * 128 + F.tid];
    for (int i = F.tid; i < 128 * 32; i += NTHREADS) { const int s = i >> 5, ch = i & 31;
        *(LAS v4u*)(F.lds + ML_VP + (ch >> 2) * ML_PLANE + s * 64 + (ch & 3) * 16) = *(const v4u*)(XM + (size_t)(row0 + s) * 1024 + hd * 256 + 8 * ch); }
    for (int i = F.tid; i < 128 * 16; i += NTHREADS) { const int s = i >> 4, ch = i & 15;
        *(LAS v4u*)(F.lds + ML_KP + s * ML_KROW + ch * 16) = *(const v4u*)(KM + (size_t)(row0 + s) * 512 + hd * 128 + 8 * ch); }
    __syncthreads();
    int l = F.lane; asm volatile("" : "+v"(l));
    const int w = F.wave, tw = w & 3, vh = w >> 2, i = l & 31, hh = l >> 5, i16 = l & 15, qq = i16 >> 2, pp = i16 & 3, g1 = (l >> 4) & 1;
    const int t = 32 * tw + i;
    bf16x8 qf[8];
#pragma unroll
    for (int ks = 0; ks < 8; ++ks) qf[ks] = *(const bf16x8*)(QM + (size_t)(row0 + t) * 512 + hd * 128 + 16 * ks + 8 * hh);
    f32x16 acc[4];
#pragma unroll
    for (int vt = 0; vt < 4; ++vt) acc[vt] = (f32x16){0.f, 0.f, 0.f, 0.f, 0.f, 0.f, 0.f, 0.f, 0.f, 0.f, 0.f, 0.f, 0.f, 0.f, 0.f, 0.f};
    const bf16* cp = (const bf16*)(a.ws + WS_CPREV) + ((size_t)unit * 256 + 128 * vh + i) * 128 + 8 * hh;
#pragma unroll
    for (int vt = 0; vt < 4; ++vt) {
#pragma unroll
        for (int ks = 0; ks < 8; ++ks) { const bf16x8 cf = *(const bf16x8*)(cp + (size_t)vt * 32 * 128 + 16 * ks); acc[vt] = __builtin_amdgcn_mfma_f32_32x32x16_bf16(cf, qf[ks], acc[vt], 0, 0, 0); }
        __builtin_amdgcn_sched_barrier(0);
    }
    float nq = 0.f;
#pragma unroll
    for (int ks = 0; ks < 8; ++ks)
#pragma unroll
        for (int j = 0; j < 8; ++j) nq += ns[16 * ks + 8 * hh + j] * bf1((bf16)qf[ks][j]);
    nq += __shfl_xor(nq, 32);
    const float Mt = Ms[t], winter = __expf(mprev - Mt);
#pragma unroll
    for (int vt = 0; vt < 4; ++vt)
#pragma unroll
        for (int rg = 0; rg < 16; ++rg) acc[vt][rg] *= winter;
    float den = 0.f;
    const LAS unsigned char* kb = F.lds + ML_KP + i * ML_KROW + 8 * hh * 2;
    const LAS unsigned char* vb = F.lds + ML_VP + (4 * vh) * ML_PLANE + (4 * hh + qq) * 64 + (16 * g1 + 4 * pp) * 2;
    const LAS float* asl = as + 4 * hh;
    for (int st = 0; st <= tw; ++st) {
        f32x16 X = {0.f, 0.f, 0.f, 0.f, 0.f, 0.f, 0.f, 0.f, 0.f, 0.f, 0.f, 0.f, 0.f, 0.f, 0.f, 0.f};
#pragma unroll
        for (int ks = 0; ks < 8; ++ks) { const bf16x8 kf = *(const LAS bf16x8*)(kb + st * 32 * ML_KROW + ks * 32); X = __builtin_amdgcn_mfma_f32_32x32x16_bf16(kf, qf[ks], X, 0, 0, 0); }
        const bool diag = st == tw;
#pragma unroll
        for (int rg = 0; rg < 16; ++rg) { const int so = (rg & 3) + 8 * (rg >> 2);
            float wgt = __expf(asl[st * 32 + so] - Mt);
            if (diag && so + 4 * hh > i) wgt = 0.f;
            const float p = X[rg] * wgt; X[rg] = p; den += p; }
#pragma unroll
        for (int s2 = 0; s2 < 2; ++s2) {
            v4u pw; pw.x = pg8::cvt_pk_bf16(X[8 * s2 + 0], X[8 * s2 + 1]); pw.y = pg8::cvt_pk_bf16(X[8 * s2 + 2], X[8 * s2 + 3]); pw.z = pg8::cvt_pk_bf16(X[8 * s2 + 4], X[8 * s2 + 5]); pw.w = pg8::cvt_pk_bf16(X[8 * s2 + 6], X[8 * s2 + 7]);
            const bf16x8 pf = __builtin_bit_cast(bf16x8, pw);
#pragma unroll
            for (int vt = 0; vt < 4; ++vt) {
                const s16x4 lo = tr_read(vb + vt * ML_PLANE + (st * 32 + 16 * s2) * 64), hi = tr_read(vb + vt * ML_PLANE + (st * 32 + 16 * s2) * 64 + 512);
                const bf16x8 vf = (bf16x8){lo[0], lo[1], lo[2], lo[3], hi[0], hi[1], hi[2], hi[3]};
                acc[vt] = __builtin_amdgcn_mfma_f32_32x32x16_bf16(vf, pf, acc[vt], 0, 0, 0);
            }
        }
    }
    den += __shfl_xor(den, 32);
    den += winter * nq;
    const float rden = 1.f / fmaxf(fabsf(den), __expf(-bs[t] - Mt));
    float s1 = 0.f;
#pragma unroll
    for (int vt = 0; vt < 4; ++vt)
#pragma unroll
        for (int rg = 0; rg < 16; ++rg) { acc[vt][rg] *= rden; s1 += acc[vt][rg]; }
    s1 += __shfl_xor(s1, 32);
    if (hh == 0) stt[w * 32 + i] = s1;
    __syncthreads();
    const float mu = (stt[w * 32 + i] + stt[(w ^ 4) * 32 + i]) * (1.f / 256.f);
    float s2v = 0.f;
#pragma unroll
    for (int vt = 0; vt < 4; ++vt)
#pragma unroll
        for (int rg = 0; rg < 16; ++rg) { acc[vt][rg] -= mu; s2v += acc[vt][rg] * acc[vt][rg]; }
    s2v += __shfl_xor(s2v, 32);
    __syncthreads();
    if (hh == 0) stt[w * 32 + i] = s2v;
    __syncthreads();
    const float rs = rsqrtf((stt[w * 32 + i] + stt[(w ^ 4) * 32 + i]) * (1.f / 256.f) + EPS);
    LAS unsigned char* hrow = F.lds + t * ML_HROW + (128 * vh + 4 * hh) * 2;
#pragma unroll
    for (int vt = 0; vt < 4; ++vt)
#pragma unroll
        for (int rg = 0; rg < 4; ++rg) { v2u o; o.x = pg8::cvt_pk_bf16(acc[vt][4 * rg] * rs, acc[vt][4 * rg + 1] * rs); o.y = pg8::cvt_pk_bf16(acc[vt][4 * rg + 2] * rs, acc[vt][4 * rg + 3] * rs);
            *(LAS v2u*)(hrow + (32 * vt + 8 * rg) * 2) = o; }
    __syncthreads();
    const bf16* OM = (const bf16*)(a.ws + WS_OM); const bf16* ZM = (const bf16*)(a.ws + WS_ZM); const bf16* CA = (const bf16*)(a.ws + WS_CACT); bf16* A4 = (bf16*)(a.ws + WS_A4);
    for (int idx = F.tid; idx < 128 * 32; idx += NTHREADS) { const int tt = idx >> 5, ch = idx & 31; const size_t off = (size_t)(row0 + tt) * 1024 + hd * 256 + 8 * ch;
        const v4u hn = *(const LAS v4u*)(F.lds + tt * ML_HROW + ch * 16), om = *(const v4u*)(OM + off), zm = *(const v4u*)(ZM + off), ca = *(const v4u*)(CA + off);
        const f32x4 n0 = *(const f32x4*)(a.in[I_MNORM] + hd * 256 + 8 * ch), n1 = *(const f32x4*)(a.in[I_MNORM] + hd * 256 + 8 * ch + 4), k0 = *(const f32x4*)(a.in[I_MSKIP] + hd * 256 + 8 * ch), k1 = *(const f32x4*)(a.in[I_MSKIP] + hd * 256 + 8 * ch + 4);
        v4u o;
        o.x = pk2((bflo(om.x) * bflo(hn.x) * n0.x + k0.x * bflo(ca.x)) * bflo(zm.x), (bfhi(om.x) * bfhi(hn.x) * n0.y + k0.y * bfhi(ca.x)) * bfhi(zm.x));
        o.y = pk2((bflo(om.y) * bflo(hn.y) * n0.z + k0.z * bflo(ca.y)) * bflo(zm.y), (bfhi(om.y) * bfhi(hn.y) * n0.w + k0.w * bfhi(ca.y)) * bfhi(zm.y));
        o.z = pk2((bflo(om.z) * bflo(hn.z) * n1.x + k1.x * bflo(ca.z)) * bflo(zm.z), (bfhi(om.z) * bfhi(hn.z) * n1.y + k1.y * bfhi(ca.z)) * bfhi(zm.z));
        o.w = pk2((bflo(om.w) * bflo(hn.w) * n1.z + k1.z * bflo(ca.w)) * bflo(zm.w), (bfhi(om.w) * bfhi(hn.w) * n1.w + k1.w * bfhi(ca.w)) * bfhi(zm.w));
        *(v4u*)(A4 + off) = o; }
}

struct EpiMQK {
    static constexpr bool PERM = true, AFTER_DRAIN = false;
    unsigned char* ws;
    __device__ __forceinline__ void operator()(const pg8::f32x4 (&acc)[2][2][4][2], const pg8::Unit& u, int wr, int wc, int fr, int fq) const {
        const int row0 = u.pm * 256 + wr * 64 + fr, col = u.pn * 128 + wc * 32 + 8 * fq;
#pragma unroll
        for (int ai = 0; ai < 2; ++ai)
#pragma unroll
            for (int m = 0; m < 4; ++m)
#pragma unroll
                for (int bj = 0; bj < 2; ++bj) { bf16* dst = (bf16*)(ws + (bj ? WS_KM : WS_QM)) + (size_t)(row0 + ai * 128 + m * 16) * 512 + col;
                    const pg8::f32x4 v0 = acc[ai][bj][m][0], v1 = acc[ai][bj][m][1];
                    v4u w; w.x = pg8::cvt_pk_bf16(v0[0], v0[1]); w.y = pg8::cvt_pk_bf16(v0[2], v0[3]); w.z = pg8::cvt_pk_bf16(v1[0], v1[1]); w.w = pg8::cvt_pk_bf16(v1[2], v1[3]);
                    *(v4u*)dst = w; }
    }
};
template <int STAGE> struct EpiBranch {
    static constexpr bool PERM = true, AFTER_DRAIN = false;
    unsigned char* ws;
    __device__ __forceinline__ void operator()(const pg8::f32x4 (&acc)[2][2][4][2], const pg8::Unit& u, int wr, int wc, int fr, int fq) const {
        const int row0 = u.pm * 256 + wr * 64 + fr, col0 = u.pn * 256 + wc * 32 + 8 * fq;
        const bf16* G = (const bf16*)(ws + (STAGE == 0 ? WS_GA : WS_GM)); bf16* PA = (bf16*)(ws + WS_PA); bf16* MR = (bf16*)(ws + WS_MRG);
#pragma unroll
        for (int ai = 0; ai < 2; ++ai)
#pragma unroll
            for (int m = 0; m < 4; ++m)
#pragma unroll
                for (int bj = 0; bj < 2; ++bj) { const size_t off = (size_t)(row0 + ai * 128 + m * 16) * 1024 + col0 + bj * 128;
                    const v4u gg = *(const v4u*)(G + off); const pg8::f32x4 v0 = acc[ai][bj][m][0], v1 = acc[ai][bj][m][1];
                    float r[8] = {v0[0] * bflo(gg.x), v0[1] * bfhi(gg.x), v0[2] * bflo(gg.y), v0[3] * bfhi(gg.y), v1[0] * bflo(gg.z), v1[1] * bfhi(gg.z), v1[2] * bflo(gg.w), v1[3] * bfhi(gg.w)};
                    if (STAGE == 1) { const v4u pp = *(const v4u*)(PA + off); r[0] += bflo(pp.x); r[1] += bfhi(pp.x); r[2] += bflo(pp.y); r[3] += bfhi(pp.y); r[4] += bflo(pp.z); r[5] += bfhi(pp.z); r[6] += bflo(pp.w); r[7] += bfhi(pp.w); }
                    v4u w; w.x = pg8::cvt_pk_bf16(r[0], r[1]); w.y = pg8::cvt_pk_bf16(r[2], r[3]); w.z = pg8::cvt_pk_bf16(r[4], r[5]); w.w = pg8::cvt_pk_bf16(r[6], r[7]);
                    *(v4u*)((STAGE == 0 ? PA : MR) + off) = w; }
    }
};
struct EpiOut {
    static constexpr bool PERM = false, AFTER_DRAIN = false;
    unsigned char* ws; float* out; const float* xp; const float* xs;
    __device__ __forceinline__ void operator()(const pg8::f32x4 (&acc)[2][2][4][2], const pg8::Unit& u, int wr, int wc, int fr, int fq) const {
        const int row0 = u.pm * 256 + wr * 64 + fr, col0 = u.pn * 256 + wc * 32 + 4 * fq;
        const float* gate = (const float*)(ws + WS_GATE); float* SSQ = (float*)(ws + WS_SSQ);
#pragma unroll
        for (int ai = 0; ai < 2; ++ai)
#pragma unroll
            for (int m = 0; m < 4; ++m) { const int r = row0 + ai * 128 + m * 16;
                const int b = r < MP ? (r >> 13) : 2 + ((r - MP) >> 3);
                const float* xrow = r < MP ? xp + (size_t)r * 1024 : xs + (size_t)(r - MP) * 1024;
                float ss = 0.f;
#pragma unroll
                for (int bj = 0; bj < 2; ++bj)
#pragma unroll
                    for (int n = 0; n < 2; ++n) { const int c = col0 + bj * 128 + n * 16;
                        const pg8::f32x4 gv = *(const pg8::f32x4*)(gate + (size_t)b * 1024 + c), xv = *(const pg8::f32x4*)(xrow + c);
                        const pg8::f32x4 y = xv + gv * acc[ai][bj][m][n];
                        ss += (y[0] * y[0] + y[1] * y[1]) + (y[2] * y[2] + y[3] * y[3]);
                        *(pg8::f32x4*)(out + (size_t)r * 1024 + c) = y; }
                ss += __shfl_xor(ss, 16); ss += __shfl_xor(ss, 32);
                if (fq == 0) SSQ[(size_t)r * 16 + u.pn * 4 + wc] = ss; }
    }
};
__device__ __forceinline__ void final_norm(const Args& a, Frame& F) {
    const int gw = F.vcu * NWAVES + F.wave, NGW = F.G * NWAVES; const float* SSQ = (const float*)(a.ws + WS_SSQ); const float* fg = a.in[I_FG];
    for (int r = gw; r < M; r += NGW) {
        float s = F.lane < 16 ? SSQ[(size_t)r * 16 + F.lane] : 0.f; s = wave_sum(s);
        const float rstd = rsqrtf(s * (1.f / 1024.f) + EPS);
        f32x4* row = (f32x4*)(a.out + (size_t)r * 1024);
#pragma unroll
        for (int j = 0; j < 4; ++j) { const f32x4 y = row[64 * j + F.lane], g = *(const f32x4*)(fg + 4 * (64 * j + F.lane)); row[64 * j + F.lane] = y * rstd * g; }
    }
}

#ifndef MK_SPLIT
#define MK_SPLIT 0
#endif
constexpr int N_PHASES = 11;
__global__ void __launch_bounds__(NTHREADS, 2) mk_fwd(Args args) {
    extern __shared__ __attribute__((aligned(16))) unsigned char lds_raw[];
    Frame F;
    F.lds = (LAS unsigned char*)lds_raw;
    F.MISC = (volatile LAS unsigned*)(F.lds + MISC_OFF);
    F.tid = threadIdx.x; F.lane = F.tid & 63; F.wave = __builtin_amdgcn_readfirstlane(F.tid >> 6);
    F.G = gridDim.x; { const int bx = blockIdx.x; F.vcu = (F.G % 8 == 0) ? (bx % 8) * (F.G / 8) + bx / 8 : bx; }
    F.ctl = (gu32*)(args.ws + WS_CTL);
    for (int u = F.tid; u < (LDS_BYTES - LDSCTL_OFF) / 4; u += NTHREADS) ((LAS unsigned*)(F.lds + LDSCTL_OFF))[u] = 0u;
    __syncthreads();
    XcdBarrier bar; bar.bar = (unsigned*)(F.ctl + CW_BAR); bar.x = 0; bar.st = nullptr;
    if (!MK_SPLIT) bar = xcd_barrier_post((unsigned*)(F.ctl + CW_BAR), F.MISC + 8);
    const int lo = args.ph_lo, hi = args.ph_hi;
#ifndef PH_MASK
#define PH_MASK 0xffff
#endif
#define IN(k) (((PH_MASK >> (k)) & 1) && lo <= (k) && (k) < hi)
#define SEAM(k) do { if (IN(k) && IN((k) + 1)) xcd_barrier(bar); } while (0)

    if (IN(0)) { p0_prologue(args, F); } SEAM(0);
    if (IN(1)) { p1_hprep(args, F); } SEAM(1);
    if (IN(2)) {
        pg8::Gemm g{(const pg8::bf16_t*)(args.ws + WS_HN), (const pg8::bf16_t*)(args.ws + WS_WIN), M, NREG, 1024, 1024, 0};
        pg8::StaticOrder S; S.init(M, NREG, F.G, (int)blockIdx.x);
        EpiG1 E{args.ws, args.out};
        pg8::gemm_phase<EpiG1, pg8::StaticOrder, true, true>(F.lds, g, S, E);
    } SEAM(2);
    if (IN(3)) {
        for (int it = F.vcu; it < M / 64; it += F.G) conv_item(args, F, it);
        LAS float* pscr = (LAS float*)(F.lds + F.wave * 1024);
        const int gw = F.vcu * NWAVES + F.wave, NGW = F.G * NWAVES;
        for (int task = gw; task < MS * 24; task += NGW) { const int row = MP + task / 24, gh = task % 24; attn_valu_task(args, F, row, gh >> 3, gh & 7, pscr); }
        for (int au = F.vcu; au < NBP * 3 * 8 * 32; au += F.G) attn_mfma_unit(args, F, au);
        __syncthreads();
    } SEAM(3);
    if (IN(4)) {
        pg8::Gemm g{(const pg8::bf16_t*)(args.ws + WS_CACT), (const pg8::bf16_t*)(args.ws + WS_WQK), M, 1024, 256, 1024, 256};
        pg8::StaticOrder S; S.init(M, 1024, F.G, (int)blockIdx.x);
        EpiMQK E{args.ws};
        pg8::gemm_phase<EpiMQK, pg8::StaticOrder, true, true>(F.lds, g, S, E);
        combine_rows(args, F);
    } SEAM(4);
    if (IN(5)) {
        for (int it = F.vcu; it < NUNIT + DBS * 4; it += F.G) {
            if (it < NUNIT) ml_dc_unit(args, F, it);
            else { const int u = it - NUNIT, b = u >> 2, hd = u & 3;
                mlstm_recurrent_unit(args, F, MP + b * 8, 8, hd, args.in[I_SC] + (size_t)u * 32768, args.in[I_SN] + (size_t)u * 128, args.in[I_SM] + u,
                                     args.out + O_CSTS + (size_t)u * 32768, args.out + O_NS + (size_t)u * 128, args.out + O_MS + u); }
        }
    } SEAM(5);
    if (IN(6)) ml_cscan(args, F);
    SEAM(6);
    if (IN(7)) { for (int it = F.vcu; it < NUNIT; it += F.G) ml_out_unit(args, F, it); __syncthreads(); }
    SEAM(7);
    if (IN(8)) {
        { pg8::Gemm g{(const pg8::bf16_t*)(args.ws + WS_A3), (const pg8::bf16_t*)(args.ws + WS_WPA), M, 1024, 512, 512, 0};
          pg8::StaticOrder S; S.init(M, 1024, F.G, (int)blockIdx.x); EpiBranch<0> E{args.ws};
          pg8::gemm_phase<EpiBranch<0>, pg8::StaticOrder, true, true>(F.lds, g, S, E); }
        VM_WAIT(); __syncthreads();
        { pg8::Gemm g{(const pg8::bf16_t*)(args.ws + WS_A4), (const pg8::bf16_t*)(args.ws + WS_WPM), M, 1024, 1024, 1024, 0};
          pg8::StaticOrder S; S.init(M, 1024, F.G, (int)blockIdx.x); EpiBranch<1> E{args.ws};
          pg8::gemm_phase<EpiBranch<1>, pg8::StaticOrder, true, true>(F.lds, g, S, E); }
    } SEAM(8);
    if (IN(9)) {
        pg8::Gemm g{(const pg8::bf16_t*)(args.ws + WS_MRG), (const pg8::bf16_t*)(args.ws + WS_WOUT), M, 1024, 1024, 1024, 0};
        pg8::StaticOrder S; S.init(M, 1024, F.G, (int)blockIdx.x); EpiOut E{args.ws, args.out, args.in[I_XP], args.in[I_XS]};
        pg8::gemm_phase<EpiOut, pg8::StaticOrder, true, true>(F.lds, g, S, E);
    } SEAM(9);
    if (IN(10)) final_norm(args, F);
#undef IN
#undef SEAM
}

extern "C" void kernel_launch(void* const* d_in, const int* in_sizes, int n_in, void* d_out, int out_size, void* d_ws, size_t ws_size, hipStream_t stream) {
    static int grid = 0;
    if (grid == 0) {
        if (n_in != N_IN || (size_t)out_size != O_END || ws_size < WS_END) { fprintf(stderr, "kernel_launch: unexpected shapes: n_in %d out %d ws %zu (need %zu)\n", n_in, out_size, ws_size, (size_t)WS_END); grid = -1; return; }
        int dev = 0, cus = 0, per_cu = 0;
        if (hipGetDevice(&dev) != hipSuccess || hipDeviceGetAttribute(&cus, hipDeviceAttributeMultiprocessorCount, dev) != hipSuccess) { grid = -1; return; }
        if (hipFuncSetAttribute((const void*)mk_fwd, hipFuncAttributeMaxDynamicSharedMemorySize, LDS_BYTES) != hipSuccess) { fprintf(stderr, "kernel_launch: hipFuncSetAttribute failed\n"); grid = -1; return; }
        if (hipOccupancyMaxActiveBlocksPerMultiprocessor(&per_cu, (const void*)mk_fwd, NTHREADS, LDS_BYTES) != hipSuccess || per_cu < 1) { fprintf(stderr, "kernel_launch: occupancy query says %d blocks per CU\n", per_cu); (void)hipGetLastError(); grid = -1; return; }
        grid = cus;
    }
    if (grid < 0) return;
    if (hipMemsetAsync((char*)d_ws + WS_CTL, 0, CTL_ZERO_BYTES, stream) != hipSuccess) return;
    Args a{};
    for (int i = 0; i < N_IN; ++i) a.in[i] = (const float*)d_in[i];
    a.out = (float*)d_out; a.ws = (unsigned char*)d_ws;
#if MK_SPLIT
    for (int p = 0; p < N_PHASES; ++p) { a.ph_lo = p; a.ph_hi = p + 1; hipLaunchKernelGGL(mk_fwd, dim3(grid), dim3(NTHREADS), LDS_BYTES, stream, a); }
#else
    a.ph_lo = 0; a.ph_hi = N_PHASES;
    void* kargs[] = {&a};
    hipError_t e = hipLaunchCooperativeKernel((const void*)mk_fwd, dim3(grid), dim3(NTHREADS), kargs, LDS_BYTES, stream);
    if (e != hipSuccess) fprintf(stderr, "kernel_launch: cooperative launch failed: %s (grid %d)\n", hipGetErrorString(e), grid);
#endif
}
```

Baseline: 1.233 ms.

## Overlap prompt attention with mLSTM phases and split sample-row GEMMs onto spare CUs

Several changes at once. Prompt MFMA attention moves out of phase 3 and is spread across phases 5 and 6, running on CUs left idle by the mLSTM work, with the next unit's K/V/Q loads double-buffered in registers. The sample-row output projections run early on four dedicated CUs, and combine_rows is split by row range. The conv is reorganised into per-wave 8-row tasks that reuse loaded inputs, the decode attention is specialised for sample rows only, and the mLSTM gate cumsum/cummax becomes a wave scan. It also adds phase-duplication and repeat probe macros (PH_DUP, P3_REP), which risk extra work if they are set.

```diff
diff --git a/kernel.hip b/kernel.hip
--- a/kernel.hip
+++ b/kernel.hip
@@ -510,38 +510,34 @@
     }
 };
 
-__device__ __forceinline__ void conv_item(const Args& a, Frame& F, int item) {
+__device__ __forceinline__ void conv_task(const Args& a, Frame& F, int task) {
     const bf16* XM = (const bf16*)(a.ws + WS_XM); bf16* CA = (bf16*)(a.ws + WS_CACT);
-    const float* cw = a.in[I_CONVW]; const float* cb = a.in[I_CONVB]; const float* sconv = a.in[I_SCONV];
-    const int cc = F.tid & 127, c0 = 8 * cc, rg = F.tid >> 7;
+    const float* cw = a.in[I_CONVW]; const float* cb = a.in[I_CONVB];
+    const int r0 = (task >> 1) * 8, c0 = (task & 1) * 512 + 8 * F.lane;
+    const bool samp = r0 >= MP; const int t0 = samp ? 0 : (r0 & (SEQ - 1));
+    float x[11][8];
+#pragma unroll
+    for (int i = 0; i < 11; ++i) {
+        if (i >= 3 || t0 > 0) { const v4u u = *(const v4u*)(XM + (size_t)(r0 - 3 + i) * 1024 + c0);
+            x[i][0] = bflo(u.x); x[i][1] = bfhi(u.x); x[i][2] = bflo(u.y); x[i][3] = bfhi(u.y); x[i][4] = bflo(u.z); x[i][5] = bfhi(u.z); x[i][6] = bflo(u.w); x[i][7] = bfhi(u.w); }
+        else if (samp) { const float* sp = a.in[I_SCONV] + ((size_t)((r0 - MP) >> 3) * 3 + i) * 1024 + c0; const f32x4 x0 = *(const f32x4*)sp, x1 = *(const f32x4*)(sp + 4);
+            x[i][0] = x0.x; x[i][1] = x0.y; x[i][2] = x0.z; x[i][3] = x0.w; x[i][4] = x1.x; x[i][5] = x1.y; x[i][6] = x1.z; x[i][7] = x1.w; }
+        else {
+#pragma unroll
+            for (int q = 0; q < 8; ++q) x[i][q] = 0.f; }
+    }
     float w[4][8], bias[8];
 #pragma unroll
     for (int j = 0; j < 4; ++j) { const f32x4 x0 = *(const f32x4*)(cw + j * 1024 + c0), x1 = *(const f32x4*)(cw + j * 1024 + c0 + 4);
         w[j][0] = x0.x; w[j][1] = x0.y; w[j][2] = x0.z; w[j][3] = x0.w; w[j][4] = x1.x; w[j][5] = x1.y; w[j][6] = x1.z; w[j][7] = x1.w; }
     { const f32x4 x0 = *(const f32x4*)(cb + c0), x1 = *(const f32x4*)(cb + c0 + 4); bias[0] = x0.x; bias[1] = x0.y; bias[2] = x0.z; bias[3] = x0.w; bias[4] = x1.x; bias[5] = x1.y; bias[6] = x1.z; bias[7] = x1.w; }
-    for (int i = 0; i < 16; ++i) {
-        const int r = item * 64 + rg * 16 + i;
-        int t, bs = 0; const bool samp = r >= MP;
-        if (!samp) t = r & (SEQ - 1); else { t = (r - MP) & 7; bs = (r - MP) >> 3; }
+#pragma unroll
+    for (int i = 0; i < 8; ++i) {
         float acc[8];
 #pragma unroll
-        for (int q = 0; q < 8; ++q) acc[q] = bias[q];
-#pragma unroll
-        for (int j = 0; j < 4; ++j) {
-            const int tp = t - 3 + j;
-            float x[8];
-            if (tp >= 0) { const v4u u = *(const v4u*)(XM + (size_t)(r - 3 + j) * 1024 + c0);
-                x[0] = bflo(u.x); x[1] = bfhi(u.x); x[2] = bflo(u.y); x[3] = bfhi(u.y); x[4] = bflo(u.z); x[5] = bfhi(u.z); x[6] = bflo(u.w); x[7] = bfhi(u.w); }
-            else if (samp) { const float* s = sconv + ((size_t)bs * 3 + (3 + tp)) * 1024 + c0; const f32x4 x0 = *(const f32x4*)s, x1 = *(const f32x4*)(s + 4);
-                x[0] = x0.x; x[1] = x0.y; x[2] = x0.z; x[3] = x0.w; x[4] = x1.x; x[5] = x1.y; x[6] = x1.z; x[7] = x1.w; }
-            else {
-#pragma unroll
-                for (int q = 0; q < 8; ++q) x[q] = 0.f; }
-#pragma unroll
-            for (int q = 0; q < 8; ++q) acc[q] += w[j][q] * x[q];
-        }
+        for (int q = 0; q < 8; ++q) acc[q] = bias[q] + w[0][q] * x[i][q] + w[1][q] * x[i + 1][q] + w[2][q] * x[i + 2][q] + w[3][q] * x[i + 3][q];
         v4u o; o.x = pk2(siluf_(acc[0]), siluf_(acc[1])); o.y = pk2(siluf_(acc[2]), siluf_(acc[3])); o.z = pk2(siluf_(acc[4]), siluf_(acc[5])); o.w = pk2(siluf_(acc[6]), siluf_(acc[7]));
-        *(v4u*)(CA + (size_t)r * 1024 + c0) = o;
+        *(v4u*)(CA + (size_t)(r0 + i) * 1024 + c0) = o;
     }
 }
 
@@ -555,48 +551,45 @@
 __device__ __forceinline__ void attn_valu_task(const Args& a, Frame& F, int row, int g, int h, LAS float* pscr) {
     const bf16* QKV = (const bf16*)(a.ws + WS_QKV);
     const int d = 1 << (2 * g), Lb = 128 << (2 * g);
-    const bool samp = row >= MP;
-    const int b = samp ? (row - MP) >> 3 : row >> 13, t = samp ? (row - MP) & 7 : row & (SEQ - 1);
-    const float* cache = a.in[g == 0 ? I_KV128 : g == 1 ? I_KV512 : I_KV2048];
-    const float* rel = a.in[I_REL];
-    const int jj = F.lane >> 2, eq = F.lane & 3;
-    float q[16];
-    { const bf16* qp = QKV + (size_t)row * 4608 + g * 512 + h * 64 + 16 * eq; const v4u u0 = *(const v4u*)qp, u1 = *(const v4u*)(qp + 8);
-      q[0] = bflo(u0.x); q[1] = bfhi(u0.x); q[2] = bflo(u0.y); q[3] = bfhi(u0.y); q[4] = bflo(u0.z); q[5] = bfhi(u0.z); q[6] = bflo(u0.w); q[7] = bfhi(u0.w);
-      q[8] = bflo(u1.x); q[9] = bfhi(u1.x); q[10] = bflo(u1.y); q[11] = bfhi(u1.y); q[12] = bflo(u1.z); q[13] = bfhi(u1.z); q[14] = bflo(u1.w); q[15] = bfhi(u1.w); }
-    float s[9]; float mx = -INFINITY;
-#pragma unroll
-    for (int it = 0; it < 9; ++it) {
-        const int j = 16 * it + jj; float dot = 0.f; bool valid = j <= 128;
-        const int p = (samp ? Lb + t : t) - d * j;
-        valid = valid && p >= 0;
-        if (valid) {
-            if (samp && p < Lb) { const float* kp = cache + (((size_t)b * Lb + p) * 2 + 0) * 512 + h * 64 + 16 * eq;
-#pragma unroll
-                for (int c = 0; c < 4; ++c) { const f32x4 kv = *(const f32x4*)(kp + 4 * c); dot += q[4 * c] * kv.x + q[4 * c + 1] * kv.y + q[4 * c + 2] * kv.z + q[4 * c + 3] * kv.w; } }
-            else { const int krow = samp ? MP + b * 8 + (p - Lb) : b * SEQ + p; const bf16* kp = QKV + (size_t)krow * 4608 + 1536 + g * 512 + h * 64 + 16 * eq; const v4u u0 = *(const v4u*)kp, u1 = *(const v4u*)(kp + 8);
-                dot = q[0] * bflo(u0.x) + q[1] * bfhi(u0.x) + q[2] * bflo(u0.y) + q[3] * bfhi(u0.y) + q[4] * bflo(u0.z) + q[5] * bfhi(u0.z) + q[6] * bflo(u0.w) + q[7] * bfhi(u0.w)
-                    + q[8] * bflo(u1.x) + q[9] * bfhi(u1.x) + q[10] * bflo(u1.y) + q[11] * bfhi(u1.y) + q[12] * bflo(u1.z) + q[13] * bfhi(u1.z) + q[14] * bflo(u1.w) + q[15] * bfhi(u1.w); }
-        }
-        dot += __shfl_xor(dot, 1); dot += __shfl_xor(dot, 2);
-        const float bias = rel[t5_bucket(d * (j <= 128 ? j : 128)) * 24 + g * 8 + h];
-        s[it] = valid ? dot * 0.125f + bias : -INFINITY;
-        mx = fmaxf(mx, s[it]);
-    }
-    mx = wave_max(mx);
-    float l = 0.f;
-#pragma unroll
-    for (int it = 0; it < 9; ++it) { const float p = __expf(s[it] - mx); s[it] = p; if (eq == 0) { l += p; const int j = 16 * it + jj; if (j <= 128) pscr[j] = p; } }
-    l = wave_sum(l);
+    const int b = (row - MP) >> 3, t = (row - MP) & 7, jn = t / d;
+    const float* cache = a.in[g == 0 ? I_KV128 : g == 1 ? I_KV512 : I_KV2048] + (size_t)b * Lb * 1024 + h * 64;
+    const bf16* newkv = QKV + (size_t)(MP + b * 8) * 4608 + g * 512 + h * 64;
+    const float* rel = a.in[I_REL] + g * 8 + h;
+    LAS float* qs = pscr + 160;
+    const float qv = bf1(QKV[(size_t)row * 4608 + g * 512 + h * 64 + F.lane]);
+    qs[F.lane] = qv;
     LDS_WAIT(); asm volatile("" ::: "memory");
-    float o = 0.f;
-    const int jmax = samp ? 128 : min(128, t / d);
-    for (int j = 0; j <= jmax; ++j) {
-        const int p = (samp ? Lb + t : t) - d * j; float vv;
-        if (samp && p < Lb) vv = cache[(((size_t)b * Lb + p) * 2 + 1) * 512 + h * 64 + F.lane];
-        else { const int vrow = samp ? MP + b * 8 + (p - Lb) : b * SEQ + p; vv = bf1(QKV[(size_t)vrow * 4608 + 3072 + g * 512 + h * 64 + F.lane]); }
-        o += pscr[j] * vv;
-    }
+    float sc[2];
+#pragma unroll
+    for (int it = 0; it < 2; ++it) {
+        const int j = 64 * it + F.lane, p = Lb + t - d * j; float dot = 0.f;
+        if (j <= jn) { const bf16* kp = newkv + (size_t)(p - Lb) * 4608 + 1536;
+#pragma unroll
+            for (int c = 0; c < 8; ++c) { const v4u u = *(const v4u*)(kp + 8 * c); const f32x4 q0 = *(const LAS f32x4*)(qs + 8 * c), q1 = *(const LAS f32x4*)(qs + 8 * c + 4);
+                dot += q0.x * bflo(u.x) + q0.y * bfhi(u.x) + q0.z * bflo(u.y) + q0.w * bfhi(u.y) + q1.x * bflo(u.z) + q1.y * bfhi(u.z) + q1.z * bflo(u.w) + q1.w * bfhi(u.w); } }
+        else { const float* kp = cache + (size_t)p * 1024; f32x4 kv[16];
+#pragma unroll
+            for (int c = 0; c < 16; ++c) kv[c] = *(const f32x4*)(kp + 4 * c);
+#pragma unroll
+            for (int c = 0; c < 16; ++c) { const f32x4 q = *(const LAS f32x4*)(qs + 4 * c); dot += q.x * kv[c].x + q.y * kv[c].y + q.z * kv[c].z + q.w * kv[c].w; } }
+        sc[it] = dot * 0.125f + rel[t5_bucket(d * j) * 24];
+    }
+    const float s128 = wave_sum(qv * cache[(size_t)t * 1024 + F.lane]) * 0.125f + rel[t5_bucket(d * 128) * 24];
+    const float mx = fmaxf(wave_max(fmaxf(sc[0], sc[1])), s128);
+    const float p0 = __expf(sc[0] - mx), p1 = __expf(sc[1] - mx), p128 = __expf(s128 - mx);
+    const float l = wave_sum(p0 + p1) + p128;
+    pscr[F.lane] = p0; pscr[64 + F.lane] = p1;
+    LDS_WAIT(); asm volatile("" ::: "memory");
+    float o = p128 * cache[(size_t)t * 1024 + 512 + F.lane];
+    for (int j = 0; j <= jn; ++j) o += pscr[j] * bf1(newkv[(size_t)(t - d * j) * 4608 + 3072 + F.lane]);
+    const float* vp = cache + (size_t)(Lb + t) * 1024 + 512 + F.lane;
+    int j = jn + 1;
+    for (; j + 40 <= 128; j += 40) { float vv[40];
+#pragma unroll
+        for (int c = 0; c < 40; ++c) vv[c] = vp[-(ptrdiff_t)(j + c) * d * 1024];
+#pragma unroll
+        for (int c = 0; c < 40; ++c) o += pscr[j + c] * vv[c]; }
+    for (; j < 128; ++j) o += pscr[j] * vp[-(ptrdiff_t)j * d * 1024];
     o *= fast_rcp(l);
     ((bf16*)(a.ws + WS_OG))[(size_t)row * 1536 + g * 512 + h * 64 + F.lane] = (bf16)f2bf(o);
     if (F.lane == 0) ((float*)(a.ws + WS_LSE))[(size_t)row * 24 + g * 8 + h] = mx + __logf(l);
@@ -608,28 +601,45 @@
 __device__ __forceinline__ int crow(int r, int hi) { return (r & 3) + 8 * (r >> 2) + 4 * hi; }
 typedef short v4i16_t __attribute__((ext_vector_type(4)));
 __device__ __forceinline__ s16x4 tr_read(const LAS unsigned char* p) { return __builtin_bit_cast(s16x4, __builtin_amdgcn_ds_read_tr16_b64_v4i16((LAS v4i16_t*)p)); }
-__device__ __forceinline__ void attn_mfma_unit(const Args& a, Frame& F, int au) {
+constexpr int NAU = NBP * 3 * 8 * 32, ATT_P5 = 384;
+struct AttnDec { int b, g, h, d, np, r; };
+__device__ __forceinline__ AttnDec attn_decode(int au) {
+    AttnDec u; const int pr = au & 31, bgh = au >> 5, bg = bgh >> 3; u.h = bgh & 7; u.g = bg % 3; u.b = bg / 3;
+    u.d = 1 << (2 * u.g); const int ppr = 32 >> (2 * u.g); u.np = pr & (ppr - 1); u.r = pr >> (5 - 2 * u.g); return u;
+}
+__device__ __forceinline__ void attn_load(const bf16* QKV, const AttnDec& u, int tid, int wave, int lane, v4u (&kreg)[6], v4u (&vreg)[6], bf16x8 (&qn)[4]) {
+    const size_t colq = (size_t)u.g * 512 + u.h * 64;
+#pragma unroll
+    for (int k = 0; k < 6; ++k) { const int i = tid + NTHREADS * k, c = i >> 3, ch = i & 7, uu = 256 * u.np - 128 + c;
+        kreg[k] = (v4u){0u, 0u, 0u, 0u}; vreg[k] = (v4u){0u, 0u, 0u, 0u};
+        if (uu >= 0) { const bf16* rp = QKV + ((size_t)u.b * SEQ + (size_t)uu * u.d + u.r) * 4608 + colq + 8 * ch; kreg[k] = *(const v4u*)(rp + 1536); vreg[k] = *(const v4u*)(rp + 3072); } }
+    const size_t qrow = (size_t)u.b * SEQ + (size_t)(256 * u.np + 32 * wave + (lane & 31)) * u.d + u.r;
+#pragma unroll
+    for (int s = 0; s < 4; ++s) qn[s] = *(const bf16x8*)(QKV + qrow * 4608 + colq + 16 * s + 8 * (lane >> 5));
+}
+__device__ __forceinline__ void attn_prompt_phase(const Args& a, Frame& F, int first, int stride, int end) {
     const bf16* QKV = (const bf16*)(a.ws + WS_QKV);
-    const int pr = au & 31, bgh = au >> 5, h = bgh & 7, bg = bgh >> 3, g = bg % 3, b = bg / 3;
-    const int d = 1 << (2 * g), ppr = 32 >> (2 * g), np = pr & (ppr - 1), r = pr >> (5 - 2 * g);
     LAS unsigned char* Kl = F.lds + AT_K_OFF; LAS unsigned char* Vl = F.lds + AT_V_OFF; LAS float* tb = (LAS float*)(F.lds + AT_TB_OFF);
-    const size_t colq = (size_t)g * 512 + h * 64;
-    __syncthreads();
-    for (int i = F.tid; i < 384 * 8; i += NTHREADS) {
-        const int c = i >> 3, ch = i & 7, u = 256 * np - 128 + c;
-        v4u kv = (v4u){0u, 0u, 0u, 0u}, vv = (v4u){0u, 0u, 0u, 0u};
-        if (u >= 0) { const bf16* rp = QKV + ((size_t)b * SEQ + (size_t)u * d + r) * 4608 + colq + 8 * ch; kv = *(const v4u*)(rp + 1536); vv = *(const v4u*)(rp + 3072); }
-        *(LAS v4u*)(Kl + c * AT_KROW + ch * 16) = kv;
-        *(LAS v4u*)(Vl + (ch >> 2) * AT_VPLANE + c * 64 + (ch & 3) * 16) = vv;
-    }
+    v4u kreg[6], vreg[6]; bf16x8 qn[4];
+    int au = first;
+    if (au < end) attn_load(QKV, attn_decode(au), F.tid, F.wave, F.lane, kreg, vreg, qn);
+    for (; au < end; au += stride) {
+        const AttnDec U = attn_decode(au); const int b = U.b, g = U.g, h = U.h, d = U.d, np = U.np, r = U.r;
+        const size_t colq = (size_t)g * 512 + h * 64;
+        __syncthreads();
+#pragma unroll
+        for (int k = 0; k < 6; ++k) { const int i = F.tid + NTHREADS * k, c = i >> 3, ch = i & 7;
+            *(LAS v4u*)(Kl + c * AT_KROW + ch * 16) = kreg[k];
+            *(LAS v4u*)(Vl + (ch >> 2) * AT_VPLANE + c * 64 + (ch & 3) * 16) = vreg[k]; }
     if (F.tid < 192) { const int dist = 160 - F.tid; tb[F.tid] = (dist >= 0 && dist <= 128) ? a.in[I_REL][t5_bucket(dist * d) * 24 + g * 8 + h] * 1.4426950408889634f : -INFINITY; }
-    __syncthreads();
+        __syncthreads();
+        bf16x8 qf[4];
+#pragma unroll
+        for (int s = 0; s < 4; ++s) qf[s] = qn[s];
+        if (au + stride < end) attn_load(QKV, attn_decode(au + stride), F.tid, F.wave, F.lane, kreg, vreg, qn);
     int l = F.lane; asm volatile("" : "+v"(l));
     const int w = F.wave, i = l & 31, hh = l >> 5;
-    const size_t qrow = (size_t)b * SEQ + (size_t)(256 * np + 32 * w + i) * d + r;
-    bf16x8 qf[4];
-#pragma unroll
-    for (int s = 0; s < 4; ++s) qf[s] = *(const bf16x8*)(QKV + qrow * 4608 + colq + 16 * s + 8 * hh);
+        const size_t qrow = (size_t)b * SEQ + (size_t)(256 * np + 32 * w + i) * d + r;
     f32x16 st[5];
 #pragma unroll
     for (int kt = 0; kt < 5; ++kt) {
@@ -693,12 +703,13 @@
         for (int rg = 0; rg < 4; ++rg) { v2u o; o.x = pg8::cvt_pk_bf16(oacc[et][4 * rg] * inv, oacc[et][4 * rg + 1] * inv); o.y = pg8::cvt_pk_bf16(oacc[et][4 * rg + 2] * inv, oacc[et][4 * rg + 3] * inv);
             *(v2u*)(orow + 32 * et + 8 * rg + 4 * hh) = o; }
     if (hh == 0) ((float*)(a.ws + WS_LSE))[qrow * 24 + g * 8 + h] = (mx + __log2f(lsum)) * 0.6931471805599453f;
-}
-
-__device__ __forceinline__ void combine_rows(const Args& a, Frame& F) {
+    }
+    __syncthreads();
+}
+__device__ __forceinline__ void combine_rows(const Args& a, Frame& F, int row_lo, int row_hi) {
     const bf16* OG = (const bf16*)(a.ws + WS_OG); const float* LSE = (const float*)(a.ws + WS_LSE); const bf16* ZA = (const bf16*)(a.ws + WS_ZA); bf16* A3 = (bf16*)(a.ws + WS_A3);
-    for (size_t i = (size_t)F.vcu * NTHREADS + F.tid; i < (size_t)M * 64; i += (size_t)F.G * NTHREADS) {
-        const int row = (int)(i >> 6), ch = (int)(i & 63) * 8, h = ch >> 6;
+    for (size_t i = (size_t)F.vcu * NTHREADS + F.tid; i < (size_t)(row_hi - row_lo) * 64; i += (size_t)F.G * NTHREADS) {
+        const int row = row_lo + (int)(i >> 6), ch = (int)(i & 63) * 8, h = ch >> 6;
         const float l0 = LSE[(size_t)row * 24 + h], l1 = LSE[(size_t)row * 24 + 8 + h], l2 = LSE[(size_t)row * 24 + 16 + h];
         const float mx = fmaxf(l0, fmaxf(l1, l2)); float a0 = __expf(l0 - mx), a1 = __expf(l1 - mx), a2 = __expf(l2 - mx); const float inv = fast_rcp(a0 + a1 + a2); a0 *= inv; a1 *= inv; a2 *= inv;
         const v4u o0 = *(const v4u*)(OG + (size_t)row * 1536 + ch), o1 = *(const v4u*)(OG + (size_t)row * 1536 + 512 + ch), o2 = *(const v4u*)(OG + (size_t)row * 1536 + 1024 + ch), z = *(const v4u*)(ZA + (size_t)row * 512 + ch);
@@ -785,12 +796,22 @@
 constexpr int ML_HROW = 528;
 static_assert(ML_ARR + 6 * 512 + 2048 <= RING_BYTES && 128 * ML_HROW <= ML_ARR, "mLSTM LDS");
 
-__device__ __forceinline__ void ml_gates(const Args& a, Frame& F, int row0, int hd, LAS float* as, LAS float* bs) {
+__device__ __forceinline__ void ml_gates(const Args& a, Frame& F, int row0, int hd, LAS float* as, LAS float* bs, LAS float* cms, LAS float* tmp) {
     const float* GT = (const float*)(a.ws + WS_GATES); const float* bif = a.in[I_BIF];
-    if (F.tid < 128) { const size_t r = (size_t)(row0 + F.tid); as[F.tid] = GT[r * 8 + hd] + bif[hd]; bs[F.tid] = logsigmoidf_(GT[r * 8 + 4 + hd] + bif[4 + hd]); }
-    __syncthreads();
-    if (F.tid == 0) { float run = 0.f;
-        for (int s = 0; s < 128; ++s) { run += bs[s]; bs[s] = run; as[s] -= run; } }
+    float ig = 0.f, x = 0.f;
+    if (F.tid < 128) { const size_t r = (size_t)(row0 + F.tid); ig = GT[r * 8 + hd] + bif[hd]; x = logsigmoidf_(GT[r * 8 + 4 + hd] + bif[4 + hd]); }
+#pragma unroll
+    for (int o = 1; o < 64; o <<= 1) { const float y = __shfl_up(x, o); if (F.lane >= o) x += y; }
+    if (F.tid == 63) tmp[0] = x;
+    __syncthreads();
+    if (F.wave == 1) x += tmp[0];
+    const float av = ig - x; float cm = av;
+#pragma unroll
+    for (int o = 1; o < 64; o <<= 1) { const float y = __shfl_up(cm, o); if (F.lane >= o) cm = fmaxf(cm, y); }
+    if (F.tid == 63) tmp[1] = cm;
+    __syncthreads();
+    if (F.wave == 1) cm = fmaxf(cm, tmp[1]);
+    if (F.tid < 128) { as[F.tid] = av; bs[F.tid] = x; cms[F.tid] = cm; }
     __syncthreads();
 }
 
@@ -799,9 +820,8 @@
     const bf16* XM = (const bf16*)(a.ws + WS_XM); const bf16* KM = (const bf16*)(a.ws + WS_KM);
     LAS float* as = (LAS float*)(F.lds + ML_ARR); LAS float* bs = as + 256; LAS float* wk = as + 384;
     __syncthreads();
-    ml_gates(a, F, row0, hd, as, bs);
-    float A = -INFINITY;
-    for (int s = 0; s < 128; ++s) A = fmaxf(A, as[s]);
+    ml_gates(a, F, row0, hd, as, bs, as + 128, as + 512);
+    const float A = as[128 + 127];
     if (F.tid < 128) wk[F.tid] = __expf(as[F.tid] - A);
     if (F.tid == 0) { float* ch = (float*)(a.ws + WS_CHST) + (size_t)unit * 2; ch[0] = bs[127]; ch[1] = A; }
     __syncthreads();
@@ -872,9 +892,9 @@
     const bf16* XM = (const bf16*)(a.ws + WS_XM); const bf16* KM = (const bf16*)(a.ws + WS_KM); const bf16* QM = (const bf16*)(a.ws + WS_QM);
     LAS float* as = (LAS float*)(F.lds + ML_ARR); LAS float* Ms = as + 128; LAS float* bs = as + 256; LAS float* ns = as + 384; LAS float* stt = as + 512;
     __syncthreads();
-    ml_gates(a, F, row0, hd, as, bs);
+    ml_gates(a, F, row0, hd, as, bs, Ms, stt);
     const float mprev = ((const float*)(a.ws + WS_MPREV))[unit];
-    if (F.tid == 0) { float cm = -INFINITY; for (int s = 0; s < 128; ++s) { cm = fmaxf(cm, as[s]); Ms[s] = fmaxf(cm, mprev); } }
+    if (F.tid < 128) Ms[F.tid] = fmaxf(Ms[F.tid], mprev);
     if (F.tid < 128) ns[F.tid] = ((const float*)(a.ws + WS_NPREV))[(size_t)unit * 128 + F.tid];
     for (int i = F.tid; i < 128 * 32; i += NTHREADS) { const int s = i >> 5, ch = i & 31;
         *(LAS v4u*)(F.lds + ML_VP + (ch >> 2) * ML_PLANE + s * 64 + (ch & 3) * 16) = *(const v4u*)(XM + (size_t)(row0 + s) * 1024 + hd * 256 + 8 * ch); }
@@ -974,6 +994,13 @@
         o.w = pk2((bflo(om.w) * bflo(hn.w) * n1.z + k1.z * bflo(ca.w)) * bflo(zm.w), (bfhi(om.w) * bfhi(hn.w) * n1.w + k1.w * bfhi(ca.w)) * bfhi(zm.w));
         *(v4u*)(A4 + off) = o; }
 }
+
+struct SampleOrder {
+    int c;
+    __device__ __forceinline__ bool next(int i, pg8::Unit& u) const { if (i > 0 || c < 0 || c >= 4) return false; u.pm = 64; u.pn = c; return true; }
+    __device__ __forceinline__ void a_ready(const pg8::Unit&) const {}
+    __device__ __forceinline__ void done(const pg8::Unit&) const {}
+};
 
 struct EpiMQK {
     static constexpr bool PERM = true, AFTER_DRAIN = false;
@@ -1063,62 +1090,82 @@
     XcdBarrier bar; bar.bar = (unsigned*)(F.ctl + CW_BAR); bar.x = 0; bar.st = nullptr;
     if (!MK_SPLIT) bar = xcd_barrier_post((unsigned*)(F.ctl + CW_BAR), F.MISC + 8);
     const int lo = args.ph_lo, hi = args.ph_hi;
+#ifndef PH_DUP
+#define PH_DUP 0
+#endif
+#ifndef P3_REP
+#define P3_REP 0
+#endif
 #ifndef PH_MASK
 #define PH_MASK 0xffff
 #endif
 #define IN(k) (((PH_MASK >> (k)) & 1) && lo <= (k) && (k) < hi)
 #define SEAM(k) do { if (IN(k) && IN((k) + 1)) xcd_barrier(bar); } while (0)
 
-    if (IN(0)) { p0_prologue(args, F); } SEAM(0);
-    if (IN(1)) { p1_hprep(args, F); } SEAM(1);
-    if (IN(2)) {
-        pg8::Gemm g{(const pg8::bf16_t*)(args.ws + WS_HN), (const pg8::bf16_t*)(args.ws + WS_WIN), M, NREG, 1024, 1024, 0};
-        pg8::StaticOrder S; S.init(M, NREG, F.G, (int)blockIdx.x);
-        EpiG1 E{args.ws, args.out};
-        pg8::gemm_phase<EpiG1, pg8::StaticOrder, true, true>(F.lds, g, S, E);
-    } SEAM(2);
-    if (IN(3)) {
-        for (int it = F.vcu; it < M / 64; it += F.G) conv_item(args, F, it);
-        LAS float* pscr = (LAS float*)(F.lds + F.wave * 1024);
-        const int gw = F.vcu * NWAVES + F.wave, NGW = F.G * NWAVES;
-        for (int task = gw; task < MS * 24; task += NGW) { const int row = MP + task / 24, gh = task % 24; attn_valu_task(args, F, row, gh >> 3, gh & 7, pscr); }
-        for (int au = F.vcu; au < NBP * 3 * 8 * 32; au += F.G) attn_mfma_unit(args, F, au);
-        __syncthreads();
-    } SEAM(3);
-    if (IN(4)) {
-        pg8::Gemm g{(const pg8::bf16_t*)(args.ws + WS_CACT), (const pg8::bf16_t*)(args.ws + WS_WQK), M, 1024, 256, 1024, 256};
-        pg8::StaticOrder S; S.init(M, 1024, F.G, (int)blockIdx.x);
-        EpiMQK E{args.ws};
-        pg8::gemm_phase<EpiMQK, pg8::StaticOrder, true, true>(F.lds, g, S, E);
-        combine_rows(args, F);
-    } SEAM(4);
-    if (IN(5)) {
-        for (int it = F.vcu; it < NUNIT + DBS * 4; it += F.G) {
-            if (it < NUNIT) ml_dc_unit(args, F, it);
-            else { const int u = it - NUNIT, b = u >> 2, hd = u & 3;
-                mlstm_recurrent_unit(args, F, MP + b * 8, 8, hd, args.in[I_SC] + (size_t)u * 32768, args.in[I_SN] + (size_t)u * 128, args.in[I_SM] + u,
-                                     args.out + O_CSTS + (size_t)u * 32768, args.out + O_NS + (size_t)u * 128, args.out + O_MS + u); }
-        }
-    } SEAM(5);
-    if (IN(6)) ml_cscan(args, F);
-    SEAM(6);
-    if (IN(7)) { for (int it = F.vcu; it < NUNIT; it += F.G) ml_out_unit(args, F, it); __syncthreads(); }
-    SEAM(7);
-    if (IN(8)) {
-        { pg8::Gemm g{(const pg8::bf16_t*)(args.ws + WS_A3), (const pg8::bf16_t*)(args.ws + WS_WPA), M, 1024, 512, 512, 0};
-          pg8::StaticOrder S; S.init(M, 1024, F.G, (int)blockIdx.x); EpiBranch<0> E{args.ws};
-          pg8::gemm_phase<EpiBranch<0>, pg8::StaticOrder, true, true>(F.lds, g, S, E); }
-        VM_WAIT(); __syncthreads();
-        { pg8::Gemm g{(const pg8::bf16_t*)(args.ws + WS_A4), (const pg8::bf16_t*)(args.ws + WS_WPM), M, 1024, 1024, 1024, 0};
-          pg8::StaticOrder S; S.init(M, 1024, F.G, (int)blockIdx.x); EpiBranch<1> E{args.ws};
-          pg8::gemm_phase<EpiBranch<1>, pg8::StaticOrder, true, true>(F.lds, g, S, E); }
-    } SEAM(8);
-    if (IN(9)) {
-        pg8::Gemm g{(const pg8::bf16_t*)(args.ws + WS_MRG), (const pg8::bf16_t*)(args.ws + WS_WOUT), M, 1024, 1024, 1024, 0};
-        pg8::StaticOrder S; S.init(M, 1024, F.G, (int)blockIdx.x); EpiOut E{args.ws, args.out, args.in[I_XP], args.in[I_XS]};
-        pg8::gemm_phase<EpiOut, pg8::StaticOrder, true, true>(F.lds, g, S, E);
-    } SEAM(9);
-    if (IN(10)) final_norm(args, F);
+#define PBODY0 do { p0_prologue(args, F); } while (0)
+    if (IN(0)) { PBODY0; if ((PH_DUP >> 0) & 1) { xcd_barrier(bar); PBODY0; } } SEAM(0);
+#define PBODY1 do { p1_hprep(args, F); } while (0)
+    if (IN(1)) { PBODY1; if ((PH_DUP >> 1) & 1) { xcd_barrier(bar); PBODY1; } } SEAM(1);
+#define PBODY2 do { pg8::Gemm g{(const pg8::bf16_t*)(args.ws + WS_HN), (const pg8::bf16_t*)(args.ws + WS_WIN), M, NREG, 1024, 1024, 0}; \
+        pg8::StaticOrder S; S.init(M, NREG, F.G, (int)blockIdx.x); \
+        EpiG1 E{args.ws, args.out}; \
+        pg8::gemm_phase<EpiG1, pg8::StaticOrder, true, true>(F.lds, g, S, E); } while (0)
+    if (IN(2)) { PBODY2; if ((PH_DUP >> 2) & 1) { xcd_barrier(bar); PBODY2; } } SEAM(2);
+#define PBODY3 do { for (int rep_ = 0; rep_ < (P3_REP == 1 ? 2 : 1); ++rep_) for (int task = F.vcu * NWAVES + F.wave; task < M / 4; task += F.G * NWAVES) conv_task(args, F, task); \
+        LAS float* pscr = (LAS float*)(F.lds + F.wave * 1024); \
+        const int gw = F.vcu * NWAVES + F.wave, NGW = F.G * NWAVES; \
+        for (int rep_ = 0; rep_ < (P3_REP == 2 ? 2 : 1); ++rep_) for (int task = gw; task < MS * 24; task += NGW) { const int row = MP + task / 24, gh = task % 24; attn_valu_task(args, F, row, gh >> 3, gh & 7, pscr); }     \
+        __syncthreads(); } while (0)
+    if (IN(3)) { PBODY3; if ((PH_DUP >> 3) & 1) { xcd_barrier(bar); PBODY3; } } SEAM(3);
+#define PBODY4 do { pg8::Gemm g{(const pg8::bf16_t*)(args.ws + WS_CACT), (const pg8::bf16_t*)(args.ws + WS_WQK), M, 1024, 256, 1024, 256}; \
+        pg8::StaticOrder S; S.init(M, 1024, F.G, (int)blockIdx.x); \
+        EpiMQK E{args.ws}; \
+        pg8::gemm_phase<EpiMQK, pg8::StaticOrder, true, true>(F.lds, g, S, E); \
+        combine_rows(args, F, MP, M); } while (0)
+    if (IN(4)) { PBODY4; if ((PH_DUP >> 4) & 1) { xcd_barrier(bar); PBODY4; } } SEAM(4);
+#define PBODY5 do { for (int it = F.vcu; it < NUNIT + DBS * 4; it += F.G) { \
+            if (it < NUNIT) ml_dc_unit(args, F, it); \
+            else { const int u = it - NUNIT, b = u >> 2, hd = u & 3; \
+                mlstm_recurrent_unit(args, F, MP + b * 8, 8, hd, args.in[I_SC] + (size_t)u * 32768, args.in[I_SN] + (size_t)u * 128, args.in[I_SM] + u, \
+                                     args.out + O_CSTS + (size_t)u * 32768, args.out + O_NS + (size_t)u * 128, args.out + O_MS + u); } \
+        } \
+        if (F.vcu >= 128) { __syncthreads(); attn_prompt_phase(args, F, F.vcu - 128, F.G - 128, ATT_P5); } } while (0)
+    if (IN(5)) { PBODY5; if ((PH_DUP >> 5) & 1) { xcd_barrier(bar); PBODY5; } } SEAM(5);
+#define PBODY6 do { ml_cscan(args, F); \
+        if (F.vcu < F.G - 4) { __syncthreads(); attn_prompt_phase(args, F, ATT_P5 + F.vcu, F.G - 4, NAU); } \
+        if (F.vcu >= F.G - 4) {                                        \
+            __syncthreads(); \
+            SampleOrder S{F.vcu - (F.G - 4)}; \
+            { pg8::Gemm g{(const pg8::bf16_t*)(args.ws + WS_A3), (const pg8::bf16_t*)(args.ws + WS_WPA), M, 1024, 512, 512, 0}; EpiBranch<0> E{args.ws}; \
+              pg8::gemm_phase<EpiBranch<0>, SampleOrder, false, true>(F.lds, g, S, E); } \
+            VM_WAIT(); __syncthreads(); \
+            { pg8::Gemm g{(const pg8::bf16_t*)(args.ws + WS_A4), (const pg8::bf16_t*)(args.ws + WS_WPM), M, 1024, 1024, 1024, 0}; EpiBranch<1> E{args.ws}; \
+              pg8::gemm_phase<EpiBranch<1>, SampleOrder, false, true>(F.lds, g, S, E); } \
+        } } while (0)
+    if (IN(6)) { PBODY6; if ((PH_DUP >> 6) & 1) { xcd_barrier(bar); PBODY6; } } SEAM(6);
+#define PBODY7 do { for (int it = F.vcu; it < NUNIT; it += F.G) ml_out_unit(args, F, it); \
+        __syncthreads(); \
+        if (F.vcu >= F.G - 4) {                                        \
+            SampleOrder S{F.vcu - (F.G - 4)}; \
+            pg8::Gemm g{(const pg8::bf16_t*)(args.ws + WS_MRG), (const pg8::bf16_t*)(args.ws + WS_WOUT), M, 1024, 1024, 1024, 0}; EpiOut E{args.ws, args.out, args.in[I_XP], args.in[I_XS]}; \
+            pg8::gemm_phase<EpiOut, SampleOrder, false, true>(F.lds, g, S, E); \
+        } \
+        combine_rows(args, F, 0, MP); } while (0)
+    if (IN(7)) { PBODY7; if ((PH_DUP >> 7) & 1) { xcd_barrier(bar); PBODY7; } } SEAM(7);
+#define PBODY8 do { { pg8::Gemm g{(const pg8::bf16_t*)(args.ws + WS_A3), (const pg8::bf16_t*)(args.ws + WS_WPA), MP, 1024, 512, 512, 0}; \
+          pg8::StaticOrder S; S.init(MP, 1024, F.G, (int)blockIdx.x); EpiBranch<0> E{args.ws}; \
+          pg8::gemm_phase<EpiBranch<0>, pg8::StaticOrder, true, true>(F.lds, g, S, E); } \
+        VM_WAIT(); __syncthreads(); \
+        { pg8::Gemm g{(const pg8::bf16_t*)(args.ws + WS_A4), (const pg8::bf16_t*)(args.ws + WS_WPM), MP, 1024, 1024, 1024, 0}; \
+          pg8::StaticOrder S; S.init(MP, 1024, F.G, (int)blockIdx.x); EpiBranch<1> E{args.ws}; \
+          pg8::gemm_phase<EpiBranch<1>, pg8::StaticOrder, true, true>(F.lds, g, S, E); } } while (0)
+    if (IN(8)) { PBODY8; if ((PH_DUP >> 8) & 1) { xcd_barrier(bar); PBODY8; } } SEAM(8);
+#define PBODY9 do { pg8::Gemm g{(const pg8::bf16_t*)(args.ws + WS_MRG), (const pg8::bf16_t*)(args.ws + WS_WOUT), MP, 1024, 1024, 1024, 0}; \
+        pg8::StaticOrder S; S.init(MP, 1024, F.G, (int)blockIdx.x); EpiOut E{args.ws, args.out, args.in[I_XP], args.in[I_XS]}; \
+        pg8::gemm_phase<EpiOut, pg8::StaticOrder, true, true>(F.lds, g, S, E); } while (0)
+    if (IN(9)) { PBODY9; if ((PH_DUP >> 9) & 1) { xcd_barrier(bar); PBODY9; } } SEAM(9);
+#define PBODY10 do { final_norm(args, F); } while (0)
+    if (IN(10)) { PBODY10; }
 #undef IN
 #undef SEAM
 }
```

After: 1.110 ms. -10.0%, faster.
